# Kernel tuning notes

Measured on AMD Instinct MI355X. Metric: run time of the kernel, lower is better.

The kernel has to match this reference:

```python
"""Hybrid decoder layer (Hymba-style parallel head groups) with macaron SwiGLU FFNs and memory cross-attention.

Inputs:
  x         (BATCH, SEQ, D_MODEL) float32   residual stream
  mem       (BATCH, MEM_LEN, D_MODEL) float32 fixed memory tokens
  positions (BATCH, SEQ) int32               absolute token positions (for rotary)
  per-layer parameters stacked with a leading DEPTH axis, plus a final norm gain.
Output:
  (BATCH, SEQ, D_MODEL) float32

Per layer:
  h = x + 1/2 * SwiGLU_1(RMSNorm(x))
  u = RMSNorm(h); [q|k|v|B|C|xc] = u @ W_in  (one combined projection)
  attention group: sliding-window (128) GQA, rotary q/k, learned per-head sinks, banded 128-blocks
  conv group:      B * causal_depthwise_conv3(C * xc)
  h = h + W_out(concat(RMSNorm(attn), RMSNorm(conv)))
  h = h + CrossAttn(RMSNorm(h), RMSNorm(mem))   (4 heads, 256 memory tokens)
  h = h + 1/2 * SwiGLU_2(RMSNorm(h))
Final RMSNorm.
"""
import jax, jax.numpy as jnp
from jax import lax

D_MODEL = 1024
BATCH = 4
SEQ = 8192
DEPTH = 1

HEAD_DIM = 64
N_Q_HEADS = 8
N_KV_HEADS = 2
Q_PER_KV = N_Q_HEADS // N_KV_HEADS
ATTN_WIDTH = N_Q_HEADS * HEAD_DIM
KV_WIDTH = N_KV_HEADS * HEAD_DIM
WINDOW = 128
BLOCK = 128
ROPE_THETA = 10000.0
CONV_WIDTH = D_MODEL - ATTN_WIDTH
CONV_KSIZE = 3
MIX_WIDTH = ATTN_WIDTH + CONV_WIDTH
IN_COLS = ATTN_WIDTH + 2 * KV_WIDTH + 3 * CONV_WIDTH
D_FF = 2816
FFN_RESIDUAL_WEIGHT = 0.5
MEM_LEN = 256
X_HEADS = 4
X_HEAD_DIM = D_MODEL // X_HEADS

RMS_EPS = 1e-5
NEG_INF = -1e30
MAX_POS_OFFSET = 4096


def rms_norm(x, gain):
    xf = x.astype(jnp.float32)
    y = xf * lax.rsqrt(jnp.mean(xf * xf, axis=-1, keepdims=True) + RMS_EPS)
    return (y * gain.astype(jnp.float32)).astype(x.dtype)


def swiglu(u, w_in, w_out):
    gate, up = jnp.split(u @ w_in, 2, axis=-1)
    return (jax.nn.silu(gate) * up) @ w_out


def rope(t, positions):
    half = HEAD_DIM // 2
    inv_freq = ROPE_THETA ** (-jnp.arange(half, dtype=jnp.float32) / half)
    ang = positions.astype(jnp.float32)[..., None] * inv_freq
    cos = jnp.cos(ang)[:, :, None, :]
    sin = jnp.sin(ang)[:, :, None, :]
    tf = t.astype(jnp.float32)
    t1, t2 = tf[..., :half], tf[..., half:]
    out = jnp.concatenate([t1 * cos - t2 * sin, t2 * cos + t1 * sin], axis=-1)
    return out.astype(t.dtype)


def sliding_window_attention(q, k, v, sinks):
    b, s = q.shape[0], q.shape[1]
    nb = s // BLOCK
    qb = q.reshape(b, nb, BLOCK, N_KV_HEADS, Q_PER_KV, HEAD_DIM)
    kb = k.reshape(b, nb, BLOCK, N_KV_HEADS, HEAD_DIM)
    vb = v.reshape(b, nb, BLOCK, N_KV_HEADS, HEAD_DIM)

    def band(t):
        prev = jnp.pad(t, ((0, 0), (1, 0), (0, 0), (0, 0), (0, 0)))[:, :-1]
        return jnp.concatenate([prev, t], axis=2)

    k_band, v_band = band(kb), band(vb)
    scores = jnp.einsum('bnqhgd,bnkhd->bnhgqk', qb, k_band).astype(jnp.float32) * (HEAD_DIM ** -0.5)
    qi = jnp.arange(BLOCK)[:, None]
    ki = jnp.arange(2 * BLOCK)[None, :]
    rel = BLOCK + qi - ki
    in_window = (rel >= 0) & (rel < WINDOW)
    blk = jnp.arange(nb)[:, None, None]
    valid = in_window[None] & ((blk > 0) | (ki[None] >= BLOCK))
    scores = jnp.where(valid[None, :, None, None], scores, NEG_INF)
    sink = sinks.astype(jnp.float32).reshape(N_KV_HEADS, Q_PER_KV)[None, None, :, :, None, None]
    sink = jnp.broadcast_to(sink, scores.shape[:-1] + (1,))
    probs = jax.nn.softmax(jnp.concatenate([scores, sink], axis=-1), axis=-1)[..., :-1]
    out = jnp.einsum('bnhgqk,bnkhd->bnqhgd', probs.astype(v.dtype), v_band)
    return out.reshape(b, s, ATTN_WIDTH)


def short_gated_conv(xc, gate_b, gate_c, conv_w):
    z = gate_c * xc
    rhs = conv_w[:, None, :].astype(z.dtype)
    conv = lax.conv_general_dilated(z, rhs, window_strides=(1,), padding=[(CONV_KSIZE - 1, 0)],
                                    dimension_numbers=('NWC', 'WIO', 'NWC'),
                                    feature_group_count=CONV_WIDTH)
    return gate_b * conv


def memory_cross_attention(u, mem_n, w_xq, w_xkv, w_xo):
    b, s, _ = u.shape
    m = mem_n.shape[1]
    q = (u @ w_xq).reshape(b, s, X_HEADS, X_HEAD_DIM)
    k, v = jnp.split(mem_n @ w_xkv, 2, axis=-1)
    k = k.reshape(b, m, X_HEADS, X_HEAD_DIM)
    v = v.reshape(b, m, X_HEADS, X_HEAD_DIM)
    scores = jnp.einsum('bshd,bmhd->bhsm', q, k).astype(jnp.float32) * (X_HEAD_DIM ** -0.5)
    probs = jax.nn.softmax(scores, axis=-1)
    o = jnp.einsum('bhsm,bmhd->bshd', probs.astype(v.dtype), v).reshape(b, s, D_MODEL)
    return o @ w_xo


def setup_inputs(seed: int = 0) -> dict:
    key = jax.random.key(seed)
    ks = jax.random.split(key, 24)
    f32 = jnp.float32

    def w(k, shape, fan_in):
        return jax.random.normal(k, shape, f32) * (fan_in ** -0.5)

    def gain(k, shape):
        return 1.0 + 0.02 * jax.random.normal(k, shape, f32)

    x = jax.random.normal(ks[0], (BATCH, SEQ, D_MODEL), f32)
    mem = jax.random.normal(ks[1], (BATCH, MEM_LEN, D_MODEL), f32)
    offsets = jax.random.randint(ks[2], (BATCH, 1), 0, MAX_POS_OFFSET, dtype=jnp.int32)
    positions = (jnp.arange(SEQ, dtype=jnp.int32)[None, :] + offsets).astype(jnp.int32)
    return {
        "x": x,
        "mem": mem,
        "positions": positions,
        "g_ffn1": gain(ks[3], (DEPTH, D_MODEL)),
        "w_ffn1_in": w(ks[4], (DEPTH, D_MODEL, 2 * D_FF), D_MODEL),
        "w_ffn1_out": w(ks[5], (DEPTH, D_FF, D_MODEL), D_FF),
        "g_mix": gain(ks[6], (DEPTH, D_MODEL)),
        "w_mix_in": w(ks[7], (DEPTH, D_MODEL, IN_COLS), D_MODEL),
        "sinks": 0.5 * jax.random.normal(ks[8], (DEPTH, N_Q_HEADS), f32),
        "conv_w": w(ks[9], (DEPTH, CONV_KSIZE, CONV_WIDTH), CONV_KSIZE),
        "g_attn_out": gain(ks[10], (DEPTH, ATTN_WIDTH)),
        "g_conv_out": gain(ks[11], (DEPTH, CONV_WIDTH)),
        "w_mix_out": w(ks[12], (DEPTH, MIX_WIDTH, D_MODEL), MIX_WIDTH),
        "g_mem": gain(ks[13], (DEPTH, D_MODEL)),
        "g_xattn": gain(ks[14], (DEPTH, D_MODEL)),
        "w_xq": w(ks[15], (DEPTH, D_MODEL, D_MODEL), D_MODEL),
        "w_xkv": w(ks[16], (DEPTH, D_MODEL, 2 * D_MODEL), D_MODEL),
        "w_xo": w(ks[17], (DEPTH, D_MODEL, D_MODEL), D_MODEL),
        "g_ffn2": gain(ks[18], (DEPTH, D_MODEL)),
        "w_ffn2_in": w(ks[19], (DEPTH, D_MODEL, 2 * D_FF), D_MODEL),
        "w_ffn2_out": w(ks[20], (DEPTH, D_FF, D_MODEL), D_FF),
        "g_final": gain(ks[21], (D_MODEL,)),
    }


def reference(x, mem, positions, g_ffn1, w_ffn1_in, w_ffn1_out, g_mix, w_mix_in, sinks, conv_w,
              g_attn_out, g_conv_out, w_mix_out, g_mem, g_xattn, w_xq, w_xkv, w_xo,
              g_ffn2, w_ffn2_in, w_ffn2_out, g_final):
    b, s, _ = x.shape
    h = x
    for l in range(DEPTH):
        h = h + FFN_RESIDUAL_WEIGHT * swiglu(rms_norm(h, g_ffn1[l]), w_ffn1_in[l], w_ffn1_out[l])

        u = rms_norm(h, g_mix[l])
        proj = u @ w_mix_in[l]
        o0 = ATTN_WIDTH
        o1 = o0 + KV_WIDTH
        o2 = o1 + KV_WIDTH
        o3 = o2 + CONV_WIDTH
        o4 = o3 + CONV_WIDTH
        q = rope(proj[..., :o0].reshape(b, s, N_Q_HEADS, HEAD_DIM), positions)
        k = rope(proj[..., o0:o1].reshape(b, s, N_KV_HEADS, HEAD_DIM), positions)
        v = proj[..., o1:o2].reshape(b, s, N_KV_HEADS, HEAD_DIM)
        gate_b = proj[..., o2:o3]
        gate_c = proj[..., o3:o4]
        xc = proj[..., o4:]

        attn = sliding_window_attention(q, k, v, sinks[l])
        conv = short_gated_conv(xc, gate_b, gate_c, conv_w[l])
        mixed = jnp.concatenate([rms_norm(attn, g_attn_out[l]), rms_norm(conv, g_conv_out[l])], axis=-1)
        h = h + mixed @ w_mix_out[l]

        h = h + memory_cross_attention(rms_norm(h, g_xattn[l]), rms_norm(mem, g_mem[l]),
                                       w_xq[l], w_xkv[l], w_xo[l])

        h = h + FFN_RESIDUAL_WEIGHT * swiglu(rms_norm(h, g_ffn2[l]), w_ffn2_in[l], w_ffn2_out[l])
    return rms_norm(h, g_final)
```

## Files before the change

kernel.hip:

```cpp
#include <hip/hip_runtime.h>
#include <hip/hip_cooperative_groups.h>
#include <cstdio>
#include <cstdint>
#include <cmath>

constexpr int DM = 1024, NB = 4, SEQ = 8192, T = NB * SEQ;
constexpr int HD = 64, NQH = 8, NKVH = 2, AW = 512, KVW = 128, WINDOW = 128, BLK = 128;
constexpr int CW = 512, INC = 2304, DFF = 2816, MEML = 256, XH = 4, XHD = 256, MROWS = NB * MEML;
constexpr float RMS_EPS = 1e-5f;
constexpr float LOG2E = 1.4426950408889634f;
constexpr float QSCALE = 0.125f * LOG2E;
constexpr float XSCALE = 0.0625f * LOG2E;

typedef unsigned short bf16_t;
__host__ __device__ __forceinline__ unsigned f2bf(float f) { unsigned u = __builtin_bit_cast(unsigned, f); return (u + 0x7fffu + ((u >> 16) & 1u)) >> 16; }
__host__ __device__ __forceinline__ float bf2f(unsigned h) { return __builtin_bit_cast(float, (h & 0xffffu) << 16); }

constexpr size_t MiB = 1u << 20;
constexpr size_t WS_CTL = 0;
constexpr size_t WS_W1I = 1 * MiB, WS_W1O = 12 * MiB, WS_WMI = 18 * MiB, WS_WMO = 23 * MiB, WS_WXQ = 25 * MiB, WS_WXKV = 27 * MiB, WS_WXO = 31 * MiB, WS_W2I = 33 * MiB, WS_W2O = 44 * MiB;
constexpr size_t WS_ROPE = 50 * MiB;
constexpr size_t WS_SS = 58 * MiB;
constexpr size_t WS_SSMEM = 68 * MiB;
constexpr size_t WS_GMO = 68 * MiB + 512 * 1024;
constexpr size_t WS_MEMB = 69 * MiB;
constexpr size_t WS_KVM = 71 * MiB;
constexpr size_t WS_HB = 76 * MiB;
constexpr size_t WS_G = 140 * MiB;
constexpr size_t WS_Q = 140 * MiB, WS_K = 172 * MiB, WS_V = 180 * MiB, WS_GB = 188 * MiB, WS_Z = 220 * MiB, WS_MIXED = 252 * MiB;
constexpr size_t WS_XQ = 140 * MiB, WS_XO = 204 * MiB;
constexpr size_t WS_END = 316 * MiB;
constexpr size_t WS_TMP = 316 * MiB;
constexpr size_t WS_NEED = 508 * MiB;
__host__ __device__ __forceinline__ size_t ws_ss(int i) { return WS_SS + (size_t)i * 2 * MiB; }
namespace pg8 {
#define PG8_LAS __attribute__((address_space(3)))
typedef unsigned short bf16_t;
typedef short bf16x8 __attribute__((ext_vector_type(8)));
typedef float f32x4 __attribute__((ext_vector_type(4)));
typedef unsigned u32x4 __attribute__((ext_vector_type(4)));
constexpr int BM = 256, BK = 64, HALF = 128, HTB = HALF * BK * 2  , STAGE_BYTES = 8 * HTB, NXCD = 8, WGM = 8;

__host__ __device__ __forceinline__ int lds_byte(int r, int c) { const int st = (r >> 4) * 2 + (c >> 5), rr = r & 15, cc = c & 31, ob = rr * 64 + cc * 2; return st * 1024 + (ob ^ (((ob >> 9) & 1) << 5)); }
__host__ __device__ __forceinline__ void stage_rc(int b, int& R, int& C) { const int st = b / 1024, sb = b % 1024, swz = sb ^ (((sb >> 9) & 1) << 5); R = (st >> 1) * 16 + swz / 64; C = (st & 1) * 32 + (swz % 64) / 2; }
__host__ __device__ __forceinline__ int perm32(int rho) { const int n = rho >> 4, i = rho & 15; return 8 * (i >> 2) + 4 * n + (i & 3); }

struct Unit { int pm, pn; };
struct Gemm { const bf16_t* A; const bf16_t* Bt; int M, N, K; };

struct StaticOrder {
    int nM, nN, nwg, G, c;
    __host__ __device__ void init(int M, int N, int G_, int c_) { nM = M / BM; nN = N / BM; nwg = nM * nN; G = G_; c = c_; }
    __host__ __device__ bool next(int i, Unit& u) const {
        const long L = (long)i * G + c; if (L >= nwg) return false;
        int wgid = (int)L; { const int q = nwg / NXCD, r = nwg % NXCD, xcd = wgid % NXCD, off = wgid / NXCD; wgid = (xcd < r ? xcd * (q + 1) : r * (q + 1) + (xcd - r) * q) + off; }
        const int nig = WGM * nN, gid = wgid / nig, fm = gid * WGM, gsz = (nM - fm) < WGM ? (nM - fm) : WGM;
        u.pm = fm + ((wgid % nig) % gsz); u.pn = (wgid % nig) / gsz; return true;
    }
    __device__ __forceinline__ void a_ready(const Unit&) const {}
    __device__ __forceinline__ void done(const Unit&) const {}
};
typedef float f32x2c_t __attribute__((ext_vector_type(2))); typedef __bf16 bf16x2c_t __attribute__((ext_vector_type(2)));
__device__ __forceinline__ unsigned cvt_pk_bf16(float lo, float hi) { f32x2c_t v = {lo, hi}; bf16x2c_t b = __builtin_convertvector(v, bf16x2c_t); return __builtin_bit_cast(unsigned, b); }
typedef float f32x2 __attribute__((ext_vector_type(2)));
template <class Epi, class Sched, bool ALIGN_EPI = false, bool SP2 = false>
__device__ __forceinline__ void gemm_phase(PG8_LAS unsigned char* lds, const Gemm g, const Sched& S, const Epi& E) {
    const int tid = threadIdx.x, wid = __builtin_amdgcn_readfirstlane(tid >> 6), lane = tid & 63, wr = wid >> 2, wc = wid & 3, fr = lane & 15, fq = lane >> 4;
    const int K = g.K, nt = K / BK;
    unsigned voffA[2], voffB[2];
#pragma unroll
    for (int i = 0; i < 2; ++i) { int R, C; stage_rc(tid * 16 + i * 8192, R, C); const int Rb = Epi::PERM ? ((R & ~31) + perm32(R & 31)) : R;
        voffA[i] = (unsigned)(R * K + C) * 2u; voffB[i] = (unsigned)(Rb * K + C) * 2u; }
    const size_t kstep = (size_t)(BK * 2);
    const size_t hstep = (size_t)HALF * K * 2;
    const size_t tstep = 2 * hstep;
    const unsigned ldsw = (unsigned)wid * 1024u;
    const int aoff = lds_byte(wr * 64 + fr, fq * 8), boff = lds_byte(wc * 32 + fr, fq * 8);
#define PG8_SA(b, h) (((b) * 2 + (h)) * HTB)
#define PG8_SB(b, h) ((4 + (b) * 2 + (h)) * HTB)
#define PG8_STAGE(bufoff, gbase, voff) do { _Pragma("unroll") for (int _i = 0; _i < 2; ++_i) \
        __builtin_amdgcn_global_load_lds((const unsigned*)((const char*)(gbase) + (voff)[_i]), (PG8_LAS unsigned*)(lds + (bufoff) + ldsw + _i * 8192), 16, 0, 0); } while (0)
#define PG8_LDA(dst, b, h) do { _Pragma("unroll") for (int m = 0; m < 4; ++m) _Pragma("unroll") for (int k = 0; k < 2; ++k) dst[m][k] = *(const PG8_LAS bf16x8*)(lds + PG8_SA(b, h) + aoff + m * 2048 + k * 1024); } while (0)
#define PG8_LDB(dst, b, h) do { _Pragma("unroll") for (int n = 0; n < 2; ++n) _Pragma("unroll") for (int k = 0; k < 2; ++k) dst[n][k] = *(const PG8_LAS bf16x8*)(lds + PG8_SB(b, h) + boff + n * 2048 + k * 1024); } while (0)
#define PG8_MMA(ai, bj, At, Bt) do { __builtin_amdgcn_s_setprio(1); _Pragma("unroll") for (int m = 0; m < 4; ++m) _Pragma("unroll") for (int n = 0; n < 2; ++n) _Pragma("unroll") for (int k = 0; k < 2; ++k) \
        acc[ai][bj][m][n] = __builtin_amdgcn_mfma_f32_16x16x32_bf16(Bt[n][k], At[m][k], acc[ai][bj][m][n], 0, 0, 0); __builtin_amdgcn_s_setprio(0); } while (0)
#define PG8_WAIT_V(n) asm volatile("s_waitcnt vmcnt(" #n ")" ::: "memory")
#define PG8_WAIT_L(n) asm volatile("s_waitcnt lgkmcnt(" #n ")" ::: "memory")
#define PG8_BAR __builtin_amdgcn_s_barrier()
#define PG8_SCHED __builtin_amdgcn_sched_barrier(0)
    Unit cur, nxt; int ui = 0;
    if (!S.next(0, cur)) return;
    f32x4 acc[2][2][4][2];
#pragma unroll
    for (int a = 0; a < 2; ++a)
#pragma unroll
        for (int b = 0; b < 2; ++b)
#pragma unroll
            for (int m = 0; m < 4; ++m)
#pragma unroll
                for (int n = 0; n < 2; ++n) acc[a][b][m][n] = (f32x4){0.f, 0.f, 0.f, 0.f};
    bf16x8 At[4][2], B0[2][2], B1[2][2];
    const char* cA = (const char*)g.A + (size_t)cur.pm * tstep; const char* cB = (const char*)g.Bt + (size_t)cur.pn * tstep;
    S.a_ready(cur);
    if constexpr (SP2) {
        PG8_STAGE(PG8_SB(0, 0), cB, voffB); PG8_STAGE(PG8_SB(0, 1), cB + hstep, voffB); PG8_STAGE(PG8_SA(0, 0), cA, voffA); PG8_STAGE(PG8_SA(0, 1), cA + hstep, voffA);
        if (wr == 1) PG8_BAR;
        PG8_WAIT_V(2); PG8_BAR;
        PG8_STAGE(PG8_SB(1, 0), cB + kstep, voffB); PG8_STAGE(PG8_SA(1, 0), cA + kstep, voffA); PG8_STAGE(PG8_SB(1, 1), cB + hstep + kstep, voffB);
        PG8_WAIT_V(6); PG8_BAR;
    } else {
        PG8_STAGE(PG8_SB(0, 0), cB, voffB); PG8_STAGE(PG8_SA(0, 0), cA, voffA); PG8_STAGE(PG8_SB(0, 1), cB + hstep, voffB); PG8_STAGE(PG8_SA(0, 1), cA + hstep, voffA);
        if (wr == 1) PG8_BAR;
        PG8_WAIT_V(4); PG8_BAR;
        PG8_STAGE(PG8_SB(1, 0), cB + kstep, voffB); PG8_STAGE(PG8_SA(1, 0), cA + kstep, voffA); PG8_STAGE(PG8_SB(1, 1), cB + hstep + kstep, voffB);
        PG8_WAIT_V(6); PG8_BAR;
    }
    for (;;) {
        const bool has_next = S.next(ui + 1, nxt);
        const char* nA = has_next ? (const char*)g.A + (size_t)nxt.pm * tstep : cA; const char* nB = has_next ? (const char*)g.Bt + (size_t)nxt.pn * tstep : cB;
        for (int t = 0; t < nt; t += 2) {
            const bool last = (t == nt - 2);
            const char* a1 = cA + (size_t)(t + 1) * kstep;
            const char* a2 = last ? nA : cA + (size_t)(t + 2) * kstep; const char* b2 = last ? nB : cB + (size_t)(t + 2) * kstep;
            const char* a3 = a2 + kstep; const char* b3 = b2 + kstep;
            if (last && has_next) S.a_ready(nxt);
            if constexpr (SP2) {
            PG8_LDB(B0, 0, 0); PG8_LDB(B1, 0, 1); PG8_SCHED; PG8_LDA(At, 0, 0); PG8_STAGE(PG8_SA(1, 1), a1 + hstep, voffA);
            PG8_WAIT_V(8); PG8_WAIT_L(0); PG8_BAR; PG8_MMA(0, 0, At, B0); PG8_MMA(0, 1, At, B1); PG8_BAR; PG8_SCHED;
            PG8_LDA(At, 0, 1); PG8_STAGE(PG8_SB(0, 0), b2, voffB); PG8_STAGE(PG8_SB(0, 1), b2 + hstep, voffB); PG8_STAGE(PG8_SA(0, 0), a2, voffA);
            PG8_WAIT_V(8); PG8_WAIT_L(0); PG8_BAR; PG8_MMA(1, 0, At, B0); PG8_MMA(1, 1, At, B1); PG8_BAR; PG8_SCHED;
            PG8_LDB(B0, 1, 0); PG8_LDB(B1, 1, 1); PG8_SCHED; PG8_LDA(At, 1, 0); PG8_STAGE(PG8_SA(0, 1), a2 + hstep, voffA);
            PG8_WAIT_V(8); PG8_WAIT_L(0); PG8_BAR; PG8_MMA(0, 0, At, B0); PG8_MMA(0, 1, At, B1); PG8_BAR; PG8_SCHED;
            PG8_LDA(At, 1, 1); PG8_STAGE(PG8_SB(1, 0), b3, voffB); PG8_STAGE(PG8_SB(1, 1), b3 + hstep, voffB); PG8_STAGE(PG8_SA(1, 0), a3, voffA);
            PG8_WAIT_V(8); PG8_WAIT_L(0); PG8_BAR; PG8_MMA(1, 0, At, B0); PG8_MMA(1, 1, At, B1); PG8_BAR; PG8_SCHED;
            } else {
            PG8_LDB(B0, 0, 0); PG8_SCHED; PG8_LDA(At, 0, 0); PG8_STAGE(PG8_SA(1, 1), a1 + hstep, voffA);
            PG8_WAIT_L(8); PG8_BAR; PG8_WAIT_L(0); PG8_MMA(0, 0, At, B0); PG8_BAR; PG8_SCHED;
            PG8_LDB(B1, 0, 1); PG8_STAGE(PG8_SB(0, 0), b2, voffB);
            PG8_BAR; PG8_WAIT_L(0); PG8_MMA(0, 1, At, B1); PG8_BAR;
            PG8_LDA(At, 0, 1); PG8_STAGE(PG8_SA(0, 0), a2, voffA);
            PG8_BAR; PG8_WAIT_L(0); PG8_MMA(1, 0, At, B0); PG8_BAR; PG8_SCHED;
            PG8_STAGE(PG8_SB(0, 1), b2 + hstep, voffB);
            PG8_WAIT_V(6); PG8_BAR; PG8_MMA(1, 1, At, B1); PG8_BAR;
            PG8_LDB(B0, 1, 0); PG8_SCHED; PG8_LDA(At, 1, 0); PG8_STAGE(PG8_SA(0, 1), a2 + hstep, voffA);
            PG8_WAIT_L(8); PG8_BAR; PG8_WAIT_L(0); PG8_MMA(0, 0, At, B0); PG8_BAR; PG8_SCHED;
            PG8_LDB(B1, 1, 1); PG8_STAGE(PG8_SB(1, 0), b3, voffB);
            PG8_BAR; PG8_WAIT_L(0); PG8_MMA(0, 1, At, B1); PG8_BAR;
            PG8_LDA(At, 1, 1); PG8_STAGE(PG8_SA(1, 0), a3, voffA);
            PG8_BAR; PG8_WAIT_L(0); PG8_MMA(1, 0, At, B0); PG8_BAR; PG8_SCHED;
            PG8_STAGE(PG8_SB(1, 1), b3 + hstep, voffB);
            PG8_WAIT_V(6); PG8_BAR; PG8_MMA(1, 1, At, B1); PG8_BAR;
            }
        }
        if constexpr (ALIGN_EPI) { if (wr == 0) PG8_BAR; }
        if constexpr (!Epi::AFTER_DRAIN) { E(acc, cur, wr, wc, fr, fq); S.done(cur); }
        if (!has_next) break;
#pragma unroll
        for (int a = 0; a < 2; ++a)
#pragma unroll
            for (int b = 0; b < 2; ++b)
#pragma unroll
                for (int m = 0; m < 4; ++m)
#pragma unroll
                    for (int n = 0; n < 2; ++n) acc[a][b][m][n] = (f32x4){0.f, 0.f, 0.f, 0.f};
        cur = nxt; cA = nA; cB = nB; ++ui;
        if constexpr (ALIGN_EPI) { if (wr == 1) PG8_BAR; }
    }
    PG8_WAIT_V(0);
    if constexpr (!ALIGN_EPI) { if (wr == 0) PG8_BAR; }
    PG8_BAR;
    if constexpr (Epi::AFTER_DRAIN) { E.fused(acc, cur, wr, wc, fr, fq, lds, wid, lane); S.done(cur); }
#undef PG8_SA
#undef PG8_SB
#undef PG8_STAGE
#undef PG8_LDA
#undef PG8_LDB
#undef PG8_MMA
#undef PG8_WAIT_V
#undef PG8_WAIT_L
#undef PG8_BAR
#undef PG8_SCHED
}

__device__ __forceinline__ float row_rstd(const float* ssp, int row, int fq) {
    const f32x4 p = *(const f32x4*)(ssp + (size_t)row * 16 + 4 * fq);
    float s = (p[0] + p[1]) + (p[2] + p[3]);
    s += __shfl_xor(s, 16); s += __shfl_xor(s, 32);
    return __builtin_amdgcn_rsqf(s * (1.0f / 1024.0f) + 1e-5f);
}
__device__ __forceinline__ u32x4 pack8(const float (&o)[8]) { u32x4 w; w.x = cvt_pk_bf16(o[0], o[1]); w.y = cvt_pk_bf16(o[2], o[3]); w.z = cvt_pk_bf16(o[4], o[5]); w.w = cvt_pk_bf16(o[6], o[7]); return w; }

struct EpiSwiGLU {
    static constexpr bool PERM = true, AFTER_DRAIN = false;
    bf16_t* G; const float* ssp;
    __device__ __forceinline__ void operator()(const f32x4 (&acc)[2][2][4][2], const Unit& u, int wr, int wc, int fr, int fq) const {
        const int row0 = u.pm * BM + wr * 64 + fr, col0 = u.pn * HALF + wc * 32 + 8 * fq;
#pragma unroll
        for (int ai = 0; ai < 2; ++ai)
#pragma unroll
            for (int m = 0; m < 4; ++m) {
                const int row = row0 + ai * HALF + m * 16; const float r = row_rstd(ssp, row, fq); float o[8];
#pragma unroll
                for (int n = 0; n < 2; ++n)
#pragma unroll
                    for (int e = 0; e < 4; ++e) { const float g = acc[ai][0][m][n][e] * r, up = acc[ai][1][m][n][e] * r;
                        o[4 * n + e] = g * __builtin_amdgcn_rcpf(1.0f + __builtin_amdgcn_exp2f(g * -1.4426950408889634f)) * up; }
                *(u32x4*)(G + (size_t)row * 2816 + col0) = pack8(o);
            }
    }
};
template <bool F32IN> struct EpiResid {
    static constexpr bool PERM = true, AFTER_DRAIN = false;
    const float* hin32; bf16_t* hb; float* ssp; float w;
    __device__ __forceinline__ void operator()(const f32x4 (&acc)[2][2][4][2], const Unit& u, int wr, int wc, int fr, int fq) const {
        const int row0 = u.pm * BM + wr * 64 + fr, col0 = u.pn * BM + wc * 32 + 8 * fq;
#pragma unroll
        for (int ai = 0; ai < 2; ++ai)
#pragma unroll
            for (int m = 0; m < 4; ++m) {
                const int row = row0 + ai * HALF + m * 16; float ss = 0.f;
#pragma unroll
                for (int bj = 0; bj < 2; ++bj) { const size_t off = (size_t)row * 1024 + col0 + bj * HALF;
                    f32x4 a0, a1;
                    if (F32IN) { a0 = *(const f32x4*)(hin32 + off); a1 = *(const f32x4*)(hin32 + off + 4); }
                    else { const u32x4 hv = *(const u32x4*)(hb + off);
                        a0 = (f32x4){__builtin_bit_cast(float, hv.x << 16), __builtin_bit_cast(float, hv.x & 0xffff0000u), __builtin_bit_cast(float, hv.y << 16), __builtin_bit_cast(float, hv.y & 0xffff0000u)};
                        a1 = (f32x4){__builtin_bit_cast(float, hv.z << 16), __builtin_bit_cast(float, hv.z & 0xffff0000u), __builtin_bit_cast(float, hv.w << 16), __builtin_bit_cast(float, hv.w & 0xffff0000u)}; }
                    const f32x4 v0 = a0 + acc[ai][bj][m][0] * w, v1 = a1 + acc[ai][bj][m][1] * w;
                    u32x4 pk; pk.x = cvt_pk_bf16(v0[0], v0[1]); pk.y = cvt_pk_bf16(v0[2], v0[3]); pk.z = cvt_pk_bf16(v1[0], v1[1]); pk.w = cvt_pk_bf16(v1[2], v1[3]);
                    *(u32x4*)(hb + off) = pk;
                    ss += (v0[0] * v0[0] + v0[1] * v0[1]) + (v0[2] * v0[2] + v0[3] * v0[3]) + (v1[0] * v1[0] + v1[1] * v1[1]) + (v1[2] * v1[2] + v1[3] * v1[3]); }
                ss += __shfl_xor(ss, 16); ss += __shfl_xor(ss, 32);
                if (fq == 0) ssp[(size_t)row * 16 + u.pn * 4 + wc] = ss;
                if (m & 1) asm volatile("" ::: "memory");
            }
    }
};
struct EpiMixIn {
    static constexpr bool PERM = true, AFTER_DRAIN = false;
    const float* ssp; const float* rope; bf16_t* Q; bf16_t* K; bf16_t* V; bf16_t* GB; bf16_t* Z;
    __device__ __forceinline__ void operator()(const f32x4 (&acc)[2][2][4][2], const Unit& u, int wr, int wc, int fr, int fq) const {
        const int row0 = u.pm * BM + wr * 64 + fr, pn = u.pn;
#pragma unroll
        for (int ai = 0; ai < 2; ++ai)
#pragma unroll
            for (int m = 0; m < 4; ++m) {
                const int row = row0 + ai * HALF + m * 16; const float r = row_rstd(ssp, row, fq);
                if (pn < 3) {
                    float t1[8], t2[8];
#pragma unroll
                    for (int n = 0; n < 2; ++n)
#pragma unroll
                        for (int e = 0; e < 4; ++e) { t1[4 * n + e] = acc[ai][0][m][n][e] * r; t2[4 * n + e] = acc[ai][1][m][n][e] * r; }
                    if (pn < 2 || wc < 2) {
                        const f32x4* rp = (const f32x4*)(rope + ((size_t)row * 32 + 8 * fq) * 2);
#pragma unroll
                        for (int i = 0; i < 4; ++i) { const f32x4 cs = rp[i];
                            { const float a = t1[2 * i], b = t2[2 * i]; t1[2 * i] = a * cs[0] - b * cs[1]; t2[2 * i] = b * cs[0] + a * cs[1]; }
                            { const float a = t1[2 * i + 1], b = t2[2 * i + 1]; t1[2 * i + 1] = a * cs[2] - b * cs[3]; t2[2 * i + 1] = b * cs[2] + a * cs[3]; } }
                    }
                    bf16_t* dst; float sc = 1.0f;
                    if (pn < 2) { dst = Q + (size_t)row * 512 + (4 * pn + wc) * 64 + 8 * fq; sc = 0.125f * 1.4426950408889634f; }
                    else if (wc < 2) dst = K + (size_t)row * 128 + wc * 64 + 8 * fq;
                    else dst = V + (size_t)row * 128 + (wc - 2) * 64 + 8 * fq;
#pragma unroll
                    for (int i = 0; i < 8; ++i) { t1[i] *= sc; t2[i] *= sc; }
                    *(u32x4*)dst = pack8(t1); *(u32x4*)(dst + 32) = pack8(t2);
                } else if (pn < 5) {
#pragma unroll
                    for (int bj = 0; bj < 2; ++bj) { float o[8];
#pragma unroll
                        for (int n = 0; n < 2; ++n)
#pragma unroll
                            for (int e = 0; e < 4; ++e) o[4 * n + e] = acc[ai][bj][m][n][e] * r;
                        *(u32x4*)(GB + (size_t)row * 512 + (pn - 3) * 256 + bj * HALF + wc * 32 + 8 * fq) = pack8(o); }
                } else {
                    float o[8];
#pragma unroll
                    for (int n = 0; n < 2; ++n)
#pragma unroll
                        for (int e = 0; e < 4; ++e) o[4 * n + e] = (acc[ai][0][m][n][e] * r) * (acc[ai][1][m][n][e] * r);
                    *(u32x4*)(Z + (size_t)row * 512 + (pn - 5) * HALF + wc * 32 + 8 * fq) = pack8(o);
                }
            }
    }
};
struct EpiScale {
    static constexpr bool PERM = true, AFTER_DRAIN = false;
    bf16_t* O; int ldo; const float* ssp; float scale;
    __device__ __forceinline__ void operator()(const f32x4 (&acc)[2][2][4][2], const Unit& u, int wr, int wc, int fr, int fq) const {
        const int row0 = u.pm * BM + wr * 64 + fr, col0 = u.pn * BM + wc * 32 + 8 * fq;
#pragma unroll
        for (int ai = 0; ai < 2; ++ai)
#pragma unroll
            for (int m = 0; m < 4; ++m) {
                const int row = row0 + ai * HALF + m * 16; const float r = row_rstd(ssp, row, fq) * scale;
#pragma unroll
                for (int bj = 0; bj < 2; ++bj) { float o[8];
#pragma unroll
                    for (int n = 0; n < 2; ++n)
#pragma unroll
                        for (int e = 0; e < 4; ++e) o[4 * n + e] = acc[ai][bj][m][n][e] * r;
                    *(u32x4*)(O + (size_t)row * ldo + col0 + bj * HALF) = pack8(o); }
            }
    }
};
struct ListOrder {
    int idx0, cnt, nN;
    __device__ bool next(int i, Unit& u) const { if (i >= cnt) return false; const int id = idx0 + i; u.pm = id / nN; u.pn = id % nN; return true; }
    __device__ __forceinline__ void a_ready(const Unit&) const {}
    __device__ __forceinline__ void done(const Unit&) const {}
};
}
namespace cg = cooperative_groups;
#define LAS __attribute__((address_space(3)))
#define GAS __attribute__((address_space(1)))
typedef unsigned v4u __attribute__((ext_vector_type(4)));
typedef unsigned v2u __attribute__((ext_vector_type(2)));
typedef float f32x4 __attribute__((ext_vector_type(4)));
typedef float f32x16 __attribute__((ext_vector_type(16)));
typedef short bf16x8 __attribute__((ext_vector_type(8)));
typedef short s16x4 __attribute__((ext_vector_type(4)));
#define LDS_WAIT() asm volatile("s_waitcnt lgkmcnt(0)" ::: "memory")
constexpr int NWAVES = 8, NTHR = 512;
constexpr int RING_BYTES = 131072, XTRA_OFF = RING_BYTES, LDS_BYTES = 147456;
constexpr int NPH = 12;

struct Args {
    const float* x; const float* mem; const int* pos; const float* g_ffn1; const float* w_ffn1_in; const float* w_ffn1_out; const float* g_mix; const float* w_mix_in;
    const float* sinks; const float* conv_w; const float* g_attn_out; const float* g_conv_out; const float* w_mix_out; const float* g_mem; const float* g_xattn;
    const float* w_xq; const float* w_xkv; const float* w_xo; const float* g_ffn2; const float* w_ffn2_in; const float* w_ffn2_out; const float* g_final;
    float* out; unsigned char* ws; int ph_lo, ph_hi;
};
__device__ __forceinline__ unsigned pk2(float lo, float hi) { return f2bf(lo) | (f2bf(hi) << 16); }
typedef float f32x2_t __attribute__((ext_vector_type(2))); typedef __bf16 bf16x2_t __attribute__((ext_vector_type(2)));
__device__ __forceinline__ unsigned cvtpk(float lo, float hi) { f32x2_t v = {lo, hi}; bf16x2_t b = __builtin_convertvector(v, bf16x2_t); return __builtin_bit_cast(unsigned, b); }
__device__ __forceinline__ float wave_sum(float v) {
#pragma unroll
    for (int o = 1; o < 64; o <<= 1) v += __shfl_xor(v, o);
    return v;
}
__device__ __forceinline__ int rowmap(int mode, int n0) {
    if (mode == 1) { const int bj = n0 >= DFF ? 1 : 0, jj = n0 - bj * DFF; return 256 * (jj >> 7) + 128 * bj + (jj & 127); }
    if (mode == 2) {
        if (n0 < 512) { const int hd = n0 >> 6, bj = (n0 >> 5) & 1; return 256 * (hd >> 2) + 128 * bj + 32 * (hd & 3); }
        if (n0 < 768) { const int c = n0 - 512, sl = c >> 6, bj = (c >> 5) & 1; return 512 + 128 * bj + 32 * sl; }
        if (n0 < 1280) return n0;
        const int c = n0 - 1280, bj = c >= 512 ? 1 : 0, cc = c - 512 * bj; return 1280 + 256 * (cc >> 7) + 128 * bj + (cc & 127);
    }
    return n0;
}
__device__ __forceinline__ void p0_transpose_item(const float* W, const float* gain, const float* gain2, int K, int N, bf16_t* WT, int mode, LAS float* scr, int item, int lane) {
    const int nblk = N / 32, kb = item / nblk, nb = item % nblk, k0 = 64 * kb, n0 = 32 * nb;
#pragma unroll 8
    for (int i = 0; i < 32; ++i) { const int kk = 2 * i + (lane >> 5), k = k0 + kk; float g = 1.0f; if (gain) g = (gain2 && k >= 512) ? gain2[k - 512] : gain[k];
        scr[kk * 33 + (lane & 31)] = W[(size_t)k * N + n0 + (lane & 31)] * g; }
    LDS_WAIT(); asm volatile("" ::: "memory");
    const int c = lane & 7, r0 = rowmap(mode, n0);
#pragma unroll
    for (int j = 0; j < 4; ++j) { const int n = (lane >> 3) + 8 * j; const LAS float* s = scr + (8 * c) * 33 + n;
        v4u o; o.x = pk2(s[0 * 33], s[1 * 33]); o.y = pk2(s[2 * 33], s[3 * 33]); o.z = pk2(s[4 * 33], s[5 * 33]); o.w = pk2(s[6 * 33], s[7 * 33]);
        *(v4u*)(WT + (size_t)(r0 + n) * K + k0 + 8 * c) = o; }
    LDS_WAIT(); asm volatile("" ::: "memory");
}
__device__ __forceinline__ void stats_row(const float* xrow, bf16_t* orow, float* ssrow, int lane) {
    const f32x4* xr = (const f32x4*)xrow + lane; f32x4 v[4]; float s = 0.f;
#pragma unroll
    for (int j = 0; j < 4; ++j) { v[j] = xr[64 * j]; s += (v[j].x * v[j].x + v[j].y * v[j].y) + (v[j].z * v[j].z + v[j].w * v[j].w); }
    s = wave_sum(s);
    v2u* o8 = (v2u*)orow + lane;
#pragma unroll
    for (int j = 0; j < 4; ++j) { v2u w; w.x = cvtpk(v[j].x, v[j].y); w.y = cvtpk(v[j].z, v[j].w); o8[64 * j] = w; }
    if (lane < 16) ssrow[lane] = lane == 0 ? s : 0.f;
}
__device__ __forceinline__ void phase_prep(const Args& a, LAS unsigned char* lds, int G, int vcu) {
    const int tid = threadIdx.x, lane = tid & 63, wave = __builtin_amdgcn_readfirstlane(tid >> 6);
    LAS float* scr = (LAS float*)(lds + wave * 16384);
    const int gw = vcu * NWAVES + wave, NGW = G * NWAVES;
    unsigned char* ws = a.ws;
    constexpr int I_FI = (DM / 64) * (2 * DFF / 32), I_FO = (DFF / 64) * (DM / 32), I_MI = (DM / 64) * (INC / 32), I_SQ = (DM / 64) * (DM / 32), I_KV = (DM / 64) * (2 * DM / 32);
    constexpr int NITEMS = 2 * I_FI + 2 * I_FO + I_MI + 3 * I_SQ + I_KV;
    for (int it = gw; it < NITEMS; it += NGW) {
        int r = it;
        if (r < I_FI) { p0_transpose_item(a.w_ffn1_in, a.g_ffn1, nullptr, DM, 2 * DFF, (bf16_t*)(ws + WS_W1I), 1, scr, r, lane); continue; } r -= I_FI;
        if (r < I_FI) { p0_transpose_item(a.w_ffn2_in, a.g_ffn2, nullptr, DM, 2 * DFF, (bf16_t*)(ws + WS_W2I), 1, scr, r, lane); continue; } r -= I_FI;
        if (r < I_FO) { p0_transpose_item(a.w_ffn1_out, nullptr, nullptr, DFF, DM, (bf16_t*)(ws + WS_W1O), 0, scr, r, lane); continue; } r -= I_FO;
        if (r < I_FO) { p0_transpose_item(a.w_ffn2_out, nullptr, nullptr, DFF, DM, (bf16_t*)(ws + WS_W2O), 0, scr, r, lane); continue; } r -= I_FO;
        if (r < I_MI) { p0_transpose_item(a.w_mix_in, a.g_mix, nullptr, DM, INC, (bf16_t*)(ws + WS_WMI), 2, scr, r, lane); continue; } r -= I_MI;
        if (r < I_SQ) { p0_transpose_item(a.w_mix_out, a.g_attn_out, a.g_conv_out, DM, DM, (bf16_t*)(ws + WS_WMO), 0, scr, r, lane); continue; } r -= I_SQ;
        if (r < I_SQ) { p0_transpose_item(a.w_xq, a.g_xattn, nullptr, DM, DM, (bf16_t*)(ws + WS_WXQ), 0, scr, r, lane); continue; } r -= I_SQ;
        if (r < I_SQ) { p0_transpose_item(a.w_xo, nullptr, nullptr, DM, DM, (bf16_t*)(ws + WS_WXO), 0, scr, r, lane); continue; } r -= I_SQ;
        p0_transpose_item(a.w_xkv, a.g_mem, nullptr, DM, 2 * DM, (bf16_t*)(ws + WS_WXKV), 0, scr, r, lane);
    }
    for (int m = gw; m < T + MROWS; m += NGW) {
        if (m < T) stats_row(a.x + (size_t)m * DM, (bf16_t*)(ws + WS_HB) + (size_t)m * DM, (float*)(ws + ws_ss(0)) + (size_t)m * 16, lane);
        else { const int r = m - T; stats_row(a.mem + (size_t)r * DM, (bf16_t*)(ws + WS_MEMB) + (size_t)r * DM, (float*)(ws + WS_SSMEM) + (size_t)r * 16, lane); }
    }
    float* rope = (float*)(ws + WS_ROPE);
    for (int i = (vcu * NTHR + tid); i < T * 32; i += G * NTHR) {
        const int row = i >> 5, d = i & 31;
        const double invf = exp2(-(double)d * (13.287712379549449 / 32.0));
        const double ang = (double)a.pos[row] * invf;
        const double kq = rint(ang * 0.15915494309189535); const double y = fma(-kq, 6.283185307179586, ang) - kq * 2.4492935982947064e-16;
        const float yf = (float)y;
        *(float2*)(rope + (size_t)i * 2) = make_float2(cosf(yf), sinf(yf));
    }
}
__device__ __forceinline__ int crow(int r, int hi) { return (r & 3) + 8 * (r >> 2) + 4 * hi; }
__device__ __forceinline__ s16x4 vtr(const LAS unsigned char* p) { typedef short v4i16_t __attribute__((ext_vector_type(4))); return __builtin_bit_cast(s16x4, __builtin_amdgcn_ds_read_tr16_b64_v4i16((LAS v4i16_t*)p)); }
#define MFMA32(A, B, C) __builtin_amdgcn_mfma_f32_32x32x16_bf16((A), (B), (C), 0, 0, 0)
__device__ __forceinline__ f32x16 mfma32z(bf16x8 a, bf16x8 b) { f32x16 r = __builtin_amdgcn_mfma_f32_32x32x16_bf16(a, b, f32x16{}, 0, 0, 0); asm volatile("" : "+v"(r) : "v"(a), "v"(b)); return r; }
__device__ __forceinline__ void phase_swa(const Args& a, LAS unsigned char* lds, int G, int vcu) {
    const int tid = threadIdx.x, lane = tid & 63, r32 = lane & 31, hi = lane >> 5, wid = __builtin_amdgcn_readfirstlane(tid >> 6);
    unsigned char* ws = a.ws;
    const bf16_t* Q = (const bf16_t*)(ws + WS_Q); const bf16_t* Kg = (const bf16_t*)(ws + WS_K); const bf16_t* Vg = (const bf16_t*)(ws + WS_V);
    const bf16_t* GB = (const bf16_t*)(ws + WS_GB); const bf16_t* Z = (const bf16_t*)(ws + WS_Z); bf16_t* MX = (bf16_t*)(ws + WS_MIXED);
    LAS float* SSX = (LAS float*)(lds + XTRA_OFF);
    const float sink2 = a.sinks[wid] * LOG2E;
    const int kvh = wid >> 2;
    for (int unit = vcu; unit < NB * (SEQ / BLK); unit += G) {
        const int b = unit / (SEQ / BLK), blk = unit % (SEQ / BLK); const size_t t0 = (size_t)b * SEQ + (size_t)blk * BLK;
#pragma unroll
        for (int kh = 0; kh < 2; ++kh)
#pragma unroll
            for (int kt = 0; kt < 4; ++kt) {
                v4u kv = (v4u){0u, 0u, 0u, 0u}, vv = (v4u){0u, 0u, 0u, 0u};
                if (blk > 0 || kt >= 2) {
                    const size_t kr = t0 - 128 + 64 * kt;
                    kv = *(const v4u*)(Kg + (kr + lane) * KVW + kh * 64 + wid * 8);
                    vv = *(const v4u*)(Vg + (kr + 16 * (wid & 3) + (lane >> 2)) * KVW + kh * 64 + (wid >> 2) * 32 + (lane & 3) * 8);
                }
                *(LAS v4u*)(lds + (kh * 4 + kt) * 8192 + wid * 1024 + lane * 16) = kv;
                *(LAS v4u*)(lds + 65536 + (kh * 4 + kt) * 8192 + wid * 1024 + lane * 16) = vv;
            }
        __syncthreads();
#pragma unroll
        for (int half = 0; half < 2; ++half) {
        v2u opk[2][2][4];
#pragma unroll
        for (int q2 = 0; q2 < 2; ++q2) { const int qs = 2 * half + q2;
            const bf16_t* Qw = Q + (t0 + 32 * qs + r32) * AW + wid * 64;
            bf16x8 qr[4];
#pragma unroll
            for (int d0 = 0; d0 < 4; ++d0) qr[d0] = *(const bf16x8*)(Qw + d0 * 16 + hi * 8);
            const int T0 = qs >> 1;
            f32x16 p[3][2];
#pragma unroll
            for (int i = 0; i < 3; ++i) {
                const LAS unsigned char* kb = lds + (kvh * 4 + T0 + i) * 8192 + hi * 1024 + r32 * 16;
#pragma unroll
                for (int d0 = 0; d0 < 4; ++d0) {
                    const bf16x8 b0 = *(const LAS bf16x8*)(kb + d0 * 2048), b1 = *(const LAS bf16x8*)(kb + d0 * 2048 + 512);
                    if (d0 == 0) { p[i][0] = mfma32z(b0, qr[0]); p[i][1] = mfma32z(b1, qr[0]); }
                    else { p[i][0] = MFMA32(b0, qr[d0], p[i][0]); p[i][1] = MFMA32(b1, qr[d0], p[i][1]); }
                }
            }
            const int qi = 32 * qs + r32; float mx = sink2;
#pragma unroll
            for (int i = 0; i < 3; ++i)
#pragma unroll
                for (int h2 = 0; h2 < 2; ++h2)
#pragma unroll
                    for (int r = 0; r < 16; ++r) { const int ki = 64 * (T0 + i) + 32 * h2 + crow(r, hi);
                        const bool ok = (ki > qi) && (ki <= qi + 128) && (blk > 0 || ki >= 128);
                        const float s = ok ? p[i][h2][r] : -1e30f; p[i][h2][r] = s; mx = fmaxf(mx, s); }
            mx = fmaxf(mx, __shfl_xor(mx, 32));
            float l = 0.f;
#pragma unroll
            for (int i = 0; i < 3; ++i)
#pragma unroll
                for (int h2 = 0; h2 < 2; ++h2)
#pragma unroll
                    for (int r = 0; r < 16; ++r) { const float e = __builtin_amdgcn_exp2f(p[i][h2][r] - mx); p[i][h2][r] = e; l += e; }
            l += __shfl_xor(l, 32); l += __builtin_amdgcn_exp2f(sink2 - mx);
            const float rl = 1.0f / l;
            f32x16 oT[2];
#pragma unroll
            for (int i = 0; i < 3; ++i) {
                const LAS unsigned char* vp = lds + 65536 + (kvh * 4 + T0 + i) * 8192 + ((lane >> 4) & 1) * 32 + (lane & 3) * 8 + (4 * hi + ((lane & 15) >> 2)) * 64;
#pragma unroll
                for (int ks = 0; ks < 4; ++ks) {
                    const f32x16& ps = p[i][ks >> 1]; const int rb = (ks & 1) * 8;
                    v4u pw; pw.x = cvtpk(ps[rb + 0], ps[rb + 1]); pw.y = cvtpk(ps[rb + 2], ps[rb + 3]); pw.z = cvtpk(ps[rb + 4], ps[rb + 5]); pw.w = cvtpk(ps[rb + 6], ps[rb + 7]);
                    const bf16x8 pf = __builtin_bit_cast(bf16x8, pw);
#pragma unroll
                    for (int d0 = 0; d0 < 2; ++d0) {
                        const s16x4 lo = vtr(vp + d0 * 4096 + ks * 1024), hh = vtr(vp + d0 * 4096 + ks * 1024 + 512);
                        const bf16x8 vf = (bf16x8){lo[0], lo[1], lo[2], lo[3], hh[0], hh[1], hh[2], hh[3]};
                        if (i == 0 && ks == 0) oT[d0] = mfma32z(vf, pf); else oT[d0] = MFMA32(vf, pf, oT[d0]);
                    }
                }
            }
            float ss = 0.f;
#pragma unroll
            for (int d0 = 0; d0 < 2; ++d0)
#pragma unroll
                for (int r = 0; r < 16; ++r) { const float o = oT[d0][r] * rl; oT[d0][r] = o; ss += o * o; }
            ss += __shfl_xor(ss, 32);
            if (hi == 0) SSX[(32 * qs + r32) * 8 + wid] = ss;
#pragma unroll
            for (int d0 = 0; d0 < 2; ++d0)
#pragma unroll
                for (int g = 0; g < 4; ++g) { v2u w; w.x = cvtpk(oT[d0][4 * g], oT[d0][4 * g + 1]); w.y = cvtpk(oT[d0][4 * g + 2], oT[d0][4 * g + 3]); opk[q2][d0][g] = w; }
        }
        __syncthreads();
#pragma unroll
        for (int q2 = 0; q2 < 2; ++q2) { const int qs = 2 * half + q2;
            const f32x4 s0 = *(const LAS f32x4*)(SSX + (32 * qs + r32) * 8), s1 = *(const LAS f32x4*)(SSX + (32 * qs + r32) * 8 + 4);
            const float tot = ((s0[0] + s0[1]) + (s0[2] + s0[3])) + ((s1[0] + s1[1]) + (s1[2] + s1[3]));
            const float ra = __builtin_amdgcn_rsqf(tot * (1.0f / AW) + RMS_EPS);
            bf16_t* dst = MX + (t0 + 32 * qs + r32) * DM + wid * 64 + 4 * hi;
#pragma unroll
            for (int d0 = 0; d0 < 2; ++d0)
#pragma unroll
                for (int g = 0; g < 4; ++g) { const v2u w = opk[q2][d0][g]; v2u o;
                    o.x = cvtpk(bf2f(w.x) * ra, bf2f(w.x >> 16) * ra); o.y = cvtpk(bf2f(w.y) * ra, bf2f(w.y >> 16) * ra);
                    *(v2u*)(dst + 32 * d0 + 8 * g) = o; }
        }
        }
        {
            const int c0 = 8 * lane; float cw[3][8];
#pragma unroll
            for (int j = 0; j < 3; ++j) { const f32x4 w0 = *(const f32x4*)(a.conv_w + j * CW + c0), w1 = *(const f32x4*)(a.conv_w + j * CW + c0 + 4);
                cw[j][0] = w0[0]; cw[j][1] = w0[1]; cw[j][2] = w0[2]; cw[j][3] = w0[3]; cw[j][4] = w1[0]; cw[j][5] = w1[1]; cw[j][6] = w1[2]; cw[j][7] = w1[3]; }
            const size_t tw = t0 + 16 * wid; const int s0 = blk * BLK + 16 * wid;
            v4u z2 = (v4u){0u, 0u, 0u, 0u}, z1 = (v4u){0u, 0u, 0u, 0u};
            if (s0 >= 2) z2 = *(const v4u*)(Z + (tw - 2) * CW + c0);
            if (s0 >= 1) z1 = *(const v4u*)(Z + (tw - 1) * CW + c0);
            for (int tt = 0; tt < 16; ++tt) {
                const v4u z0 = *(const v4u*)(Z + (tw + tt) * CW + c0), gb = *(const v4u*)(GB + (tw + tt) * CW + c0);
                float y[8]; float ss = 0.f;
#pragma unroll
                for (int e = 0; e < 4; ++e) {
                    const unsigned a2 = z2[e], a1 = z1[e], a0 = z0[e], gg = gb[e];
                    const float ylo = (cw[0][2 * e] * bf2f(a2) + cw[1][2 * e] * bf2f(a1) + cw[2][2 * e] * bf2f(a0)) * bf2f(gg);
                    const float yhi = (cw[0][2 * e + 1] * bf2f(a2 >> 16) + cw[1][2 * e + 1] * bf2f(a1 >> 16) + cw[2][2 * e + 1] * bf2f(a0 >> 16)) * bf2f(gg >> 16);
                    y[2 * e] = ylo; y[2 * e + 1] = yhi; ss += ylo * ylo + yhi * yhi;
                }
                ss = wave_sum(ss); const float rc = __builtin_amdgcn_rsqf(ss * (1.0f / CW) + RMS_EPS);
                v4u o; o.x = cvtpk(y[0] * rc, y[1] * rc); o.y = cvtpk(y[2] * rc, y[3] * rc); o.z = cvtpk(y[4] * rc, y[5] * rc); o.w = cvtpk(y[6] * rc, y[7] * rc);
                *(v4u*)(MX + (tw + tt) * DM + AW + c0) = o;
                z2 = z1; z1 = z0;
            }
        }
        __syncthreads();
    }
}
__device__ __forceinline__ void phase_xattn(const Args& a, LAS unsigned char* lds, int G, int vcu) {
    const int tid0 = threadIdx.x, wid = __builtin_amdgcn_readfirstlane(tid0 >> 6);
    unsigned char* ws = a.ws;
    const bf16_t* XQ = (const bf16_t*)(ws + WS_XQ); const bf16_t* KVM = (const bf16_t*)(ws + WS_KVM); bf16_t* XO = (bf16_t*)(ws + WS_XO);
    for (int unit = vcu; unit < (T / 256) * XH; unit += G) {
        int tid = tid0; asm volatile("" : "+v"(tid));
        const int lane = tid & 63, r32 = lane & 31, hi = lane >> 5;
        const int pm = unit / XH, h = unit % XH; const size_t t0 = (size_t)pm * 256; const int b = (int)(t0 / SEQ);
        const bf16_t* Kh = KVM + (size_t)(b * MEML) * 2 * DM + h * XHD; const bf16_t* Vh = Kh + DM;
        {   const int mq = tid >> 5, c = tid & 31;
            const unsigned loff = (unsigned)(mq * (2 * DM * 2) + c * 16);
            LAS unsigned char* d0p = lds + mq * 512 + ((c ^ mq) << 4); LAS unsigned char* d1p = lds + mq * 512 + (((c ^ mq) ^ 16) << 4);
#pragma unroll
            for (int i = 0; i < 16; ++i) { GAS const char* bp = (GAS const char*)Kh + (size_t)i * (16 * 2 * DM * 2); asm("" : "+s"(bp)); const v4u v = *(GAS const v4u*)(bp + loff); *(LAS v4u*)(((i & 1) ? d1p : d0p) + i * 8192) = v; } }
        const bf16_t* Qw = XQ + (t0 + 32 * wid + r32) * DM + h * XHD + hi * 8;
        __syncthreads();
        v4u pw[16]; float l = 0.f, m_run = -1e30f, f0 = 1.0f;
#pragma unroll
        for (int ps = 0; ps < 2; ++ps) {
            __builtin_amdgcn_sched_barrier(0);
            bf16x8 qc[4], qn[4];
#pragma unroll
            for (int dd = 0; dd < 4; ++dd) qc[dd] = *(const bf16x8*)(Qw + dd * 16);
            f32x16 p[4];
#pragma unroll
            for (int g = 0; g < 4; ++g) {
                if (g < 3) {
#pragma unroll
                    for (int dd = 0; dd < 4; ++dd) qn[dd] = *(const bf16x8*)(Qw + (4 * g + 4 + dd) * 16);
                }
#pragma unroll
                for (int dd = 0; dd < 4; ++dd) {
                    const int d0 = 4 * g + dd; unsigned ab = (unsigned)(ps * 65536 + r32 * 512 + (((2 * d0 + hi) ^ r32) << 4));
                    asm volatile("" : "+v"(ab));
#pragma unroll
                    for (int j = 0; j < 4; ++j) { const bf16x8 kf = *(const LAS bf16x8*)(lds + ab + j * 16384); if (d0 == 0) p[j] = mfma32z(kf, qc[0]); else p[j] = MFMA32(kf, qc[dd], p[j]); }
                }
                __builtin_amdgcn_sched_barrier(0);
#pragma unroll
                for (int dd = 0; dd < 4; ++dd) qc[dd] = qn[dd];
            }
            __builtin_amdgcn_sched_barrier(0);
            float mx = -1e30f;
#pragma unroll
            for (int j = 0; j < 4; ++j)
#pragma unroll
                for (int r = 0; r < 16; ++r) mx = fmaxf(mx, p[j][r]);
            mx = fmaxf(mx, __shfl_xor(mx, 32));
            const float mnew = fmaxf(m_run, mx);
            if (ps == 1) { f0 = __builtin_amdgcn_exp2f(m_run - mnew); l *= f0; }
            m_run = mnew;
            float ls = 0.f;
#pragma unroll
            for (int j = 0; j < 4; ++j) {
#pragma unroll
                for (int r = 0; r < 16; ++r) { const float e = __builtin_amdgcn_exp2f(p[j][r] - mnew); p[j][r] = e; ls += e; }
                v4u w0, w1;
                w0.x = cvtpk(p[j][0], p[j][1]); w0.y = cvtpk(p[j][2], p[j][3]); w0.z = cvtpk(p[j][4], p[j][5]); w0.w = cvtpk(p[j][6], p[j][7]);
                w1.x = cvtpk(p[j][8], p[j][9]); w1.y = cvtpk(p[j][10], p[j][11]); w1.z = cvtpk(p[j][12], p[j][13]); w1.w = cvtpk(p[j][14], p[j][15]);
                pw[8 * ps + 2 * j] = w0; pw[8 * ps + 2 * j + 1] = w1;
                __builtin_amdgcn_sched_barrier(0);
            }
            l += ls;
            __builtin_amdgcn_sched_barrier(0);
        }
        l += __shfl_xor(l, 32); const float rl = 1.0f / l;
        __syncthreads();
        {   const int mq = tid >> 5, c = tid & 31;
            const unsigned loff = (unsigned)(mq * (2 * DM * 2) + c * 16); LAS unsigned char* dp = lds + (c >> 2) * 16384 + mq * 64 + (c & 3) * 16;
#pragma unroll
            for (int i = 0; i < 16; ++i) { GAS const char* bp = (GAS const char*)Vh + (size_t)i * (16 * 2 * DM * 2); asm("" : "+s"(bp)); const v4u v = *(GAS const v4u*)(bp + loff); *(LAS v4u*)(dp + i * 1024) = v; } }
        __syncthreads();
        const LAS unsigned char* vp = lds + ((lane >> 4) & 1) * 32 + (lane & 3) * 8 + (4 * hi + ((lane & 15) >> 2)) * 64;
        bf16_t* dst = XO + (t0 + 32 * wid + r32) * DM + h * XHD + 4 * hi;
#pragma unroll
        for (int db = 0; db < 8; ++db) {
            f32x16 o;
            unsigned vb = (unsigned)(db * 16384); asm volatile("" : "+v"(vb));
#pragma unroll
            for (int ks = 0; ks < 16; ++ks) {
                const s16x4 lo = vtr(vp + vb + ks * 1024), hh = vtr(vp + vb + ks * 1024 + 512);
                const bf16x8 vf = (bf16x8){lo[0], lo[1], lo[2], lo[3], hh[0], hh[1], hh[2], hh[3]};
                if (ks == 0) o = mfma32z(vf, __builtin_bit_cast(bf16x8, pw[0])); else o = MFMA32(vf, __builtin_bit_cast(bf16x8, pw[ks]), o);
                if (ks == 7) {
#pragma unroll
                    for (int r = 0; r < 16; ++r) o[r] *= f0;
                }
            }
#pragma unroll
            for (int g = 0; g < 4; ++g) { v2u w; w.x = cvtpk(o[4 * g] * rl, o[4 * g + 1] * rl); w.y = cvtpk(o[4 * g + 2] * rl, o[4 * g + 3] * rl); *(v2u*)(dst + 32 * db + 8 * g) = w; }
        }
        __syncthreads();
    }
}
__device__ __forceinline__ void phase_final(const Args& a, int G, int vcu) {
    const int tid = threadIdx.x, lane = tid & 63, wave = tid >> 6;
    const float* ssp = (const float*)(a.ws + ws_ss(4)); const bf16_t* HB = (const bf16_t*)(a.ws + WS_HB);
    f32x4 gv[4];
#pragma unroll
    for (int j = 0; j < 2; ++j) { gv[2 * j] = *(const f32x4*)(a.g_final + 512 * j + 8 * lane); gv[2 * j + 1] = *(const f32x4*)(a.g_final + 512 * j + 8 * lane + 4); }
    for (int m = vcu * NWAVES + wave; m < T; m += G * NWAVES) {
        const f32x4 p0 = *(const f32x4*)(ssp + (size_t)m * 16), p1 = *(const f32x4*)(ssp + (size_t)m * 16 + 4), p2 = *(const f32x4*)(ssp + (size_t)m * 16 + 8), p3 = *(const f32x4*)(ssp + (size_t)m * 16 + 12);
        const float s = (((p0[0] + p0[1]) + (p0[2] + p0[3])) + ((p1[0] + p1[1]) + (p1[2] + p1[3]))) + (((p2[0] + p2[1]) + (p2[2] + p2[3])) + ((p3[0] + p3[1]) + (p3[2] + p3[3])));
        const float r = 1.0f / sqrtf(s * (1.0f / DM) + RMS_EPS);
#pragma unroll
        for (int j = 0; j < 2; ++j) { const v4u hv = *(const v4u*)(HB + (size_t)m * DM + 512 * j + 8 * lane);
            f32x4 o0 = (f32x4){bf2f(hv.x), bf2f(hv.x >> 16), bf2f(hv.y), bf2f(hv.y >> 16)}, o1 = (f32x4){bf2f(hv.z), bf2f(hv.z >> 16), bf2f(hv.w), bf2f(hv.w >> 16)};
            o0 = o0 * r * gv[2 * j]; o1 = o1 * r * gv[2 * j + 1];
            float* op = a.out + (size_t)m * DM + 512 * j + 8 * lane; *(f32x4*)op = o0; *(f32x4*)(op + 4) = o1; }
    }
}
#define XB_TMO      128
#define XB_XCNT(j)  (256  + 64 * (j))
#define XB_XSUB(j)  (1280 + 64 * (j))
#define XB_XGEN(j)  (2304 + 64 * (j))
#define XB_TOP      3328
#define XB_TOPGEN   3392
#define XCD_BAR_WORDS 3456
#define XB_SPIN_CAP (1u << 18)

__device__ __forceinline__ unsigned xb_ld(unsigned* p)              { return __hip_atomic_load(p, __ATOMIC_RELAXED, __HIP_MEMORY_SCOPE_AGENT); }
__device__ __forceinline__ unsigned xb_add(unsigned* p, unsigned v) { return __hip_atomic_fetch_add(p, v, __ATOMIC_RELAXED, __HIP_MEMORY_SCOPE_AGENT); }
__device__ __forceinline__ unsigned xb_xcc_id() { return (unsigned)__builtin_amdgcn_s_getreg((3 << 11) | 20) & 0xFu; }
#define XB_SPIN(cond, bar) do { unsigned _sp = 0; while (cond) { __builtin_amdgcn_s_sleep(1); \
    if ((++_sp & 255u) == 0u) { if (xb_ld(&(bar)[XB_TMO])) break; if (_sp > XB_SPIN_CAP) { atomicAdd(&(bar)[XB_TMO], 1u); break; } } } } while (0)

struct XcdBarrier {
    unsigned* bar; unsigned x;
    volatile LAS unsigned* st;
};

__device__ __forceinline__ XcdBarrier xcd_barrier_post(unsigned* bar, volatile LAS unsigned* st) {
    XcdBarrier b; b.bar = bar; b.x = xb_xcc_id(); b.st = st;
    if (threadIdx.x == 0) (void)xb_add(&bar[XB_XCNT(b.x)], 1u);
    return b;
}
__device__ __forceinline__ void xcd_barrier_complete(unsigned* bar, unsigned x, unsigned& nloc, unsigned& nx) {
    const unsigned G = gridDim.x * gridDim.y * gridDim.z;
    unsigned sum, cnt, mine, sp = 0u;
    for (;;) {
        sum = 0u; cnt = 0u; mine = 0u;
#pragma unroll
        for (unsigned j = 0; j < 16; ++j) { const unsigned c = xb_ld(&bar[XB_XCNT(j)]); sum += c; cnt += (c > 0u) ? 1u : 0u; mine = (j == x) ? c : mine; }
        if (sum == G) break;
        __builtin_amdgcn_s_sleep(1);
        if ((++sp & 255u) == 0u) { if (xb_ld(&bar[XB_TMO])) break; if (sp > XB_SPIN_CAP) { atomicAdd(&bar[XB_TMO], 1u); break; } }
    }
    nloc = mine > 0u ? mine : 1u; nx = cnt > 0u ? cnt : 1u;
}

__device__ __forceinline__ void xcd_barrier(const XcdBarrier& b) {
    asm volatile("s_waitcnt vmcnt(0)" ::: "memory");
    __syncthreads();
    if (threadIdx.x == 0) {
        unsigned* bar = b.bar;
        __builtin_amdgcn_s_waitcnt(0);
        unsigned nloc = b.st[0], nx = b.st[1];
        if (nloc == 0u) { xcd_barrier_complete(bar, b.x, nloc, nx); b.st[0] = nloc; b.st[1] = nx; }
        const unsigned old = xb_add(&bar[XB_XSUB(b.x)], 1u);
        const unsigned gen = old / nloc;
        if (old + 1u == (gen + 1u) * nloc) {
            __builtin_amdgcn_fence(__ATOMIC_RELEASE, "agent");
            asm volatile("s_waitcnt vmcnt(0)" ::: "memory");
            const unsigned og = xb_add(&bar[XB_TOP], 1u);
            const unsigned tg = og / nx;
            if (og + 1u == (tg + 1u) * nx) xb_add(&bar[XB_TOPGEN], 1u);
            else XB_SPIN(xb_ld(&bar[XB_TOPGEN]) == tg, bar);
            __builtin_amdgcn_fence(__ATOMIC_ACQUIRE, "agent");
            xb_add(&bar[XB_XGEN(b.x)], 1u);
            asm volatile("s_waitcnt vmcnt(0)" ::: "memory");
        } else {
            XB_SPIN(xb_ld(&bar[XB_XGEN(b.x)]) == gen, bar);
            __builtin_amdgcn_fence(__ATOMIC_ACQUIRE, "agent");
            asm volatile("s_waitcnt vmcnt(0)" ::: "memory");
        }
    }
    __syncthreads();
}

#define GEMM_PHASE(EPI, SCHED, g, S, E) pg8::gemm_phase<EPI, SCHED, true, true>(lds, g, S, E)
__device__ __forceinline__ void ph_ffn_in(LAS unsigned char* lds, unsigned char* ws, int G, int bx, size_t wofs, int ssi) {
    pg8::Gemm g{(const bf16_t*)(ws + WS_HB), (const bf16_t*)(ws + wofs), T, 2 * DFF, DM}; pg8::StaticOrder S; S.init(T, 2 * DFF, G, bx);
    pg8::EpiSwiGLU E{(bf16_t*)(ws + WS_G), (const float*)(ws + ws_ss(ssi))};
    GEMM_PHASE(pg8::EpiSwiGLU, pg8::StaticOrder, g, S, E);
}
template <bool F32IN> __device__ __forceinline__ void ph_resid(LAS unsigned char* lds, unsigned char* ws, int G, int bx, size_t aofs, size_t wofs, int K, const float* hin32, int sso, float w) {
    pg8::Gemm g{(const bf16_t*)(ws + aofs), (const bf16_t*)(ws + wofs), T, DM, K}; pg8::StaticOrder S; S.init(T, DM, G, bx);
    pg8::EpiResid<F32IN> E{hin32, (bf16_t*)(ws + WS_HB), (float*)(ws + ws_ss(sso)), w};
    GEMM_PHASE(pg8::EpiResid<F32IN>, pg8::StaticOrder, g, S, E);
}
__device__ __forceinline__ void ph_mix_in(LAS unsigned char* lds, unsigned char* ws, int G, int bx) {
    { pg8::Gemm g{(const bf16_t*)(ws + WS_HB), (const bf16_t*)(ws + WS_WMI), T, INC, DM}; pg8::StaticOrder S; S.init(T, INC, G, bx);
      pg8::EpiMixIn E{(const float*)(ws + ws_ss(1)), (const float*)(ws + WS_ROPE), (bf16_t*)(ws + WS_Q), (bf16_t*)(ws + WS_K), (bf16_t*)(ws + WS_V), (bf16_t*)(ws + WS_GB), (bf16_t*)(ws + WS_Z)};
      GEMM_PHASE(pg8::EpiMixIn, pg8::StaticOrder, g, S, E); }
    { int idx0, cnt;
      if (G == 256) { idx0 = bx - 128; cnt = (bx >= 128 && bx < 160) ? 1 : 0; }
      else { const int per = (32 + G - 1) / G; idx0 = bx * per; cnt = idx0 >= 32 ? 0 : (idx0 + per <= 32 ? per : 32 - idx0); }
      pg8::ListOrder S{idx0, cnt, 8};
      pg8::Gemm g{(const bf16_t*)(ws + WS_MEMB), (const bf16_t*)(ws + WS_WXKV), MROWS, 2 * DM, DM};
      pg8::EpiScale E{(bf16_t*)(ws + WS_KVM), 2 * DM, (const float*)(ws + WS_SSMEM), 1.0f};
      GEMM_PHASE(pg8::EpiScale, pg8::ListOrder, g, S, E); }
}
__device__ __forceinline__ void ph_xq(LAS unsigned char* lds, unsigned char* ws, int G, int bx) {
    pg8::Gemm g{(const bf16_t*)(ws + WS_HB), (const bf16_t*)(ws + WS_WXQ), T, DM, DM}; pg8::StaticOrder S; S.init(T, DM, G, bx);
    pg8::EpiScale E{(bf16_t*)(ws + WS_XQ), DM, (const float*)(ws + ws_ss(2)), XSCALE};
    GEMM_PHASE(pg8::EpiScale, pg8::StaticOrder, g, S, E);
}
#ifndef PHMASK
#define PHMASK 0xFFF
#endif
#ifndef REPEAT_PH
#define REPEAT_PH -1
#endif
__global__ void __launch_bounds__(NTHR, 2) mk_fwd(Args a) {
    extern __shared__ __attribute__((aligned(16))) unsigned char lds_raw[];
    LAS unsigned char* lds = (LAS unsigned char*)lds_raw;
    const int G = gridDim.x, bx = blockIdx.x, vcu = (G % 8 == 0) ? (bx % 8) * (G / 8) + bx / 8 : bx;
    unsigned char* ws = a.ws;
    const int lo = a.ph_lo, hi = a.ph_hi;
#define IN(k) (((PHMASK >> (k)) & 1) && lo <= (k) && (k) < hi)
    volatile LAS unsigned* bst = (volatile LAS unsigned*)(lds + XTRA_OFF + 8192);
    if (threadIdx.x < 2) bst[threadIdx.x] = 0u;
    if (bx == 0 && lo == 0) { unsigned* bw = (unsigned*)(ws + WS_CTL); for (int i = threadIdx.x; i < XCD_BAR_WORDS; i += NTHR) bw[i] = 0u; }
    __syncthreads();
    XcdBarrier bar; bar.bar = (unsigned*)(ws + WS_CTL); bar.x = 0; bar.st = bst;
#define SEAM(k) do { if (IN(k) && IN((k) + 1)) xcd_barrier(bar); } while (0)
#define RUN(k, CALL) do { if (IN(k)) { CALL; if (REPEAT_PH == (k)) { xcd_barrier(bar); CALL; } } } while (0)
#ifdef EXTRA_SYNCS
    if (lo > 100) for (int i = 0; i < EXTRA_SYNCS; ++i) cg::this_grid().sync();
#endif
    if (IN(0)) phase_prep(a, lds, G, vcu);
    if (IN(0) && IN(1)) { cg::this_grid().sync(); bar = xcd_barrier_post((unsigned*)(ws + WS_CTL), bst); }
#ifdef EXTRA_SYNCS
    for (int i = 0; i < EXTRA_SYNCS; ++i) xcd_barrier(bar);
#endif
    RUN(1, ph_ffn_in(lds, ws, G, bx, WS_W1I, 0));
    SEAM(1);
    RUN(2, ph_resid<true>(lds, ws, G, bx, WS_G, WS_W1O, DFF, a.x, 1, 0.5f));
    SEAM(2);
    RUN(3, ph_mix_in(lds, ws, G, bx));
    SEAM(3);
    RUN(4, phase_swa(a, lds, G, vcu));
    SEAM(4);
    RUN(5, ph_resid<false>(lds, ws, G, bx, WS_MIXED, WS_WMO, DM, nullptr, 2, 1.0f));
    SEAM(5);
    RUN(6, ph_xq(lds, ws, G, bx));
    SEAM(6);
    RUN(7, phase_xattn(a, lds, G, vcu));
    SEAM(7);
    RUN(8, ph_resid<false>(lds, ws, G, bx, WS_XO, WS_WXO, DM, nullptr, 3, 1.0f));
    SEAM(8);
    RUN(9, ph_ffn_in(lds, ws, G, bx, WS_W2I, 3));
    SEAM(9);
    RUN(10, ph_resid<false>(lds, ws, G, bx, WS_G, WS_W2O, DFF, nullptr, 4, 0.5f));
    SEAM(10);
    RUN(11, phase_final(a, G, vcu));
#undef IN
#undef SEAM
#undef RUN
}
static void fill_args(Args& a, void* const* d_in, void* d_out, void* d_ws) {
    a.x = (const float*)d_in[0]; a.mem = (const float*)d_in[1]; a.pos = (const int*)d_in[2]; a.g_ffn1 = (const float*)d_in[3]; a.w_ffn1_in = (const float*)d_in[4]; a.w_ffn1_out = (const float*)d_in[5];
    a.g_mix = (const float*)d_in[6]; a.w_mix_in = (const float*)d_in[7]; a.sinks = (const float*)d_in[8]; a.conv_w = (const float*)d_in[9]; a.g_attn_out = (const float*)d_in[10]; a.g_conv_out = (const float*)d_in[11];
    a.w_mix_out = (const float*)d_in[12]; a.g_mem = (const float*)d_in[13]; a.g_xattn = (const float*)d_in[14]; a.w_xq = (const float*)d_in[15]; a.w_xkv = (const float*)d_in[16]; a.w_xo = (const float*)d_in[17];
    a.g_ffn2 = (const float*)d_in[18]; a.w_ffn2_in = (const float*)d_in[19]; a.w_ffn2_out = (const float*)d_in[20]; a.g_final = (const float*)d_in[21];
    a.out = (float*)d_out; a.ws = (unsigned char*)d_ws;
}
extern "C" void kernel_launch(void* const* d_in, const int* in_sizes, int n_in, void* d_out, int out_size, void* d_ws, size_t ws_size, hipStream_t stream) {
    if (n_in != 22 || out_size != T * DM || ws_size < WS_END) { fprintf(stderr, "kernel_launch: unexpected shapes (n_in %d out %d ws %zu)\n", n_in, out_size, ws_size); return; }
    static int grid = 0;
    if (grid == 0) {
        int dev = 0, cus = 0, per_cu = 0;
        if (hipFuncSetAttribute((const void*)mk_fwd, hipFuncAttributeMaxDynamicSharedMemorySize, LDS_BYTES) != hipSuccess) { fprintf(stderr, "kernel_launch: hipFuncSetAttribute failed\n"); grid = -1; return; }
        if (hipGetDevice(&dev) != hipSuccess || hipDeviceGetAttribute(&cus, hipDeviceAttributeMultiprocessorCount, dev) != hipSuccess) { fprintf(stderr, "kernel_launch: device query failed\n"); grid = -1; return; }
        if (hipOccupancyMaxActiveBlocksPerMultiprocessor(&per_cu, (const void*)mk_fwd, NTHR, LDS_BYTES) != hipSuccess || per_cu < 1) { fprintf(stderr, "kernel_launch: occupancy query says %d blocks per CU\n", per_cu); grid = -1; return; }
        grid = cus;
    }
    if (grid < 0) return;
    Args a{}; fill_args(a, d_in, d_out, d_ws); a.ph_lo = 0; a.ph_hi = NPH;
    void* args[] = {&a};
    const hipError_t e = hipLaunchCooperativeKernel((const void*)mk_fwd, dim3(grid), dim3(NTHR), args, LDS_BYTES, stream);
    if (e != hipSuccess) fprintf(stderr, "kernel_launch: cooperative launch failed: %s (grid %d)\n", hipGetErrorString(e), grid);
}
```

Baseline: 1.652 ms.

## Quantize both FFN input GEMMs to int8 with per-row and per-column scales

Switches the two SwiGLU input projections from bf16 MFMA to int8 MFMA (16x16x64). Activations get per-row absmax int8 quantization with the RMSNorm factor folded into the row scale. Gain-folded weights get per-column absmax scales, which need a new absmax pass and an extra prep phase. A separate quantization pass over h is added before FFN2, and barrier init moves to a host memset. This halves operand bytes and doubles MFMA throughput for the largest GEMMs, at the cost of extra phases, barriers and int8 rounding error.

Measured after the change: 1.385 ms. -16.1%, faster.

```diff
diff --git a/kernel.hip b/kernel.hip
--- a/kernel.hip
+++ b/kernel.hip
@@ -29,7 +29,11 @@
 constexpr size_t WS_G = 140 * MiB;
 constexpr size_t WS_Q = 140 * MiB, WS_K = 172 * MiB, WS_V = 180 * MiB, WS_GB = 188 * MiB, WS_Z = 220 * MiB, WS_MIXED = 252 * MiB;
 constexpr size_t WS_XQ = 140 * MiB, WS_XO = 204 * MiB;
-constexpr size_t WS_END = 316 * MiB;
+constexpr size_t WS_AQ = 316 * MiB;
+constexpr size_t WS_SCA = 348 * MiB;
+constexpr size_t WS_SW = 349 * MiB;
+constexpr size_t WS_CMAX = 16384;
+constexpr size_t WS_END = 350 * MiB;
 constexpr size_t WS_TMP = 316 * MiB;
 constexpr size_t WS_NEED = 508 * MiB;
 __host__ __device__ __forceinline__ size_t ws_ss(int i) { return WS_SS + (size_t)i * 2 * MiB; }
@@ -63,6 +67,12 @@
 typedef float f32x2c_t __attribute__((ext_vector_type(2))); typedef __bf16 bf16x2c_t __attribute__((ext_vector_type(2)));
 __device__ __forceinline__ unsigned cvt_pk_bf16(float lo, float hi) { f32x2c_t v = {lo, hi}; bf16x2c_t b = __builtin_convertvector(v, bf16x2c_t); return __builtin_bit_cast(unsigned, b); }
 typedef float f32x2 __attribute__((ext_vector_type(2)));
+
+template <bool I8> __device__ __forceinline__ f32x4 mma16(bf16x8 b, bf16x8 a, f32x4 c) {
+    if constexpr (I8) { typedef int i32x4 __attribute__((ext_vector_type(4)));
+        return __builtin_bit_cast(f32x4, __builtin_amdgcn_mfma_i32_16x16x64_i8(__builtin_bit_cast(i32x4, b), __builtin_bit_cast(i32x4, a), __builtin_bit_cast(i32x4, c), 0, 0, 0)); }
+    else return __builtin_amdgcn_mfma_f32_16x16x32_bf16(b, a, c, 0, 0, 0);
+}
 template <class Epi, class Sched, bool ALIGN_EPI = false, bool SP2 = false>
 __device__ __forceinline__ void gemm_phase(PG8_LAS unsigned char* lds, const Gemm g, const Sched& S, const Epi& E) {
     const int tid = threadIdx.x, wid = __builtin_amdgcn_readfirstlane(tid >> 6), lane = tid & 63, wr = wid >> 2, wc = wid & 3, fr = lane & 15, fq = lane >> 4;
@@ -83,7 +93,7 @@
 #define PG8_LDA(dst, b, h) do { _Pragma("unroll") for (int m = 0; m < 4; ++m) _Pragma("unroll") for (int k = 0; k < 2; ++k) dst[m][k] = *(const PG8_LAS bf16x8*)(lds + PG8_SA(b, h) + aoff + m * 2048 + k * 1024); } while (0)
 #define PG8_LDB(dst, b, h) do { _Pragma("unroll") for (int n = 0; n < 2; ++n) _Pragma("unroll") for (int k = 0; k < 2; ++k) dst[n][k] = *(const PG8_LAS bf16x8*)(lds + PG8_SB(b, h) + boff + n * 2048 + k * 1024); } while (0)
 #define PG8_MMA(ai, bj, At, Bt) do { __builtin_amdgcn_s_setprio(1); _Pragma("unroll") for (int m = 0; m < 4; ++m) _Pragma("unroll") for (int n = 0; n < 2; ++n) _Pragma("unroll") for (int k = 0; k < 2; ++k) \
-        acc[ai][bj][m][n] = __builtin_amdgcn_mfma_f32_16x16x32_bf16(Bt[n][k], At[m][k], acc[ai][bj][m][n], 0, 0, 0); __builtin_amdgcn_s_setprio(0); } while (0)
+        acc[ai][bj][m][n] = mma16<Epi::I8>(Bt[n][k], At[m][k], acc[ai][bj][m][n]); __builtin_amdgcn_s_setprio(0); } while (0)
 #define PG8_WAIT_V(n) asm volatile("s_waitcnt vmcnt(" #n ")" ::: "memory")
 #define PG8_WAIT_L(n) asm volatile("s_waitcnt lgkmcnt(" #n ")" ::: "memory")
 #define PG8_BAR __builtin_amdgcn_s_barrier()
@@ -153,7 +163,11 @@
             }
         }
         if constexpr (ALIGN_EPI) { if (wr == 0) PG8_BAR; }
-        if constexpr (!Epi::AFTER_DRAIN) { E(acc, cur, wr, wc, fr, fq); S.done(cur); }
+        if constexpr (!Epi::AFTER_DRAIN) { E(acc, cur, wr, wc, fr, fq);
+#ifdef EPI_TWICE
+            if constexpr (Epi::IDEM) { asm volatile("" ::: "memory"); E(acc, cur, wr, wc, fr, fq); }
+#endif
+            S.done(cur); }
         if (!has_next) break;
 #pragma unroll
         for (int a = 0; a < 2; ++a)
@@ -191,7 +205,7 @@
 __device__ __forceinline__ u32x4 pack8(const float (&o)[8]) { u32x4 w; w.x = cvt_pk_bf16(o[0], o[1]); w.y = cvt_pk_bf16(o[2], o[3]); w.z = cvt_pk_bf16(o[4], o[5]); w.w = cvt_pk_bf16(o[6], o[7]); return w; }
 
 struct EpiSwiGLU {
-    static constexpr bool PERM = true, AFTER_DRAIN = false;
+    static constexpr bool PERM = true, AFTER_DRAIN = false, IDEM = true, I8 = false;
     bf16_t* G; const float* ssp;
     __device__ __forceinline__ void operator()(const f32x4 (&acc)[2][2][4][2], const Unit& u, int wr, int wc, int fr, int fq) const {
         const int row0 = u.pm * BM + wr * 64 + fr, col0 = u.pn * HALF + wc * 32 + 8 * fq;
@@ -209,8 +223,32 @@
             }
     }
 };
+struct EpiSwiGLU8 {
+    static constexpr bool PERM = true, AFTER_DRAIN = false, IDEM = true, I8 = true;
+    bf16_t* G; const float* sca; const float* sw;
+    __device__ __forceinline__ void operator()(const f32x4 (&acc)[2][2][4][2], const Unit& u, int wr, int wc, int fr, int fq) const {
+        const int row0 = u.pm * BM + wr * 64 + fr, col0 = u.pn * HALF + wc * 32 + 8 * fq;
+        float sg[8], su[8];
+        { const float* sp = sw + u.pn * BM + wc * 32 + 8 * fq; const f32x4 g0 = *(const f32x4*)sp, g1 = *(const f32x4*)(sp + 4), u0 = *(const f32x4*)(sp + HALF), u1 = *(const f32x4*)(sp + HALF + 4);
+#pragma unroll
+          for (int e = 0; e < 4; ++e) { sg[e] = g0[e]; sg[4 + e] = g1[e]; su[e] = u0[e]; su[4 + e] = u1[e]; } }
+#pragma unroll
+        for (int ai = 0; ai < 2; ++ai)
+#pragma unroll
+            for (int m = 0; m < 4; ++m) {
+                const int row = row0 + ai * HALF + m * 16; const float r = sca[row]; float o[8];
+#pragma unroll
+                for (int n = 0; n < 2; ++n) { typedef int i32x4 __attribute__((ext_vector_type(4)));
+                    const i32x4 gi = __builtin_bit_cast(i32x4, acc[ai][0][m][n]), ui = __builtin_bit_cast(i32x4, acc[ai][1][m][n]);
+#pragma unroll
+                    for (int e = 0; e < 4; ++e) { const float g = (float)gi[e] * (r * sg[4 * n + e]), up = (float)ui[e] * (r * su[4 * n + e]);
+                        o[4 * n + e] = g * __builtin_amdgcn_rcpf(1.0f + __builtin_amdgcn_exp2f(g * -1.4426950408889634f)) * up; } }
+                *(u32x4*)(G + (size_t)row * 2816 + col0) = pack8(o);
+            }
+    }
+};
 template <bool F32IN> struct EpiResid {
-    static constexpr bool PERM = true, AFTER_DRAIN = false;
+    static constexpr bool PERM = true, AFTER_DRAIN = false, IDEM = F32IN, I8 = false;
     const float* hin32; bf16_t* hb; float* ssp; float w;
     __device__ __forceinline__ void operator()(const f32x4 (&acc)[2][2][4][2], const Unit& u, int wr, int wc, int fr, int fq) const {
         const int row0 = u.pm * BM + wr * 64 + fr, col0 = u.pn * BM + wc * 32 + 8 * fq;
@@ -237,7 +275,7 @@
     }
 };
 struct EpiMixIn {
-    static constexpr bool PERM = true, AFTER_DRAIN = false;
+    static constexpr bool PERM = true, AFTER_DRAIN = false, IDEM = true, I8 = false;
     const float* ssp; const float* rope; bf16_t* Q; bf16_t* K; bf16_t* V; bf16_t* GB; bf16_t* Z;
     __device__ __forceinline__ void operator()(const f32x4 (&acc)[2][2][4][2], const Unit& u, int wr, int wc, int fr, int fq) const {
         const int row0 = u.pm * BM + wr * 64 + fr, pn = u.pn;
@@ -286,7 +324,7 @@
     }
 };
 struct EpiScale {
-    static constexpr bool PERM = true, AFTER_DRAIN = false;
+    static constexpr bool PERM = true, AFTER_DRAIN = false, IDEM = true, I8 = false;
     bf16_t* O; int ldo; const float* ssp; float scale;
     __device__ __forceinline__ void operator()(const f32x4 (&acc)[2][2][4][2], const Unit& u, int wr, int wc, int fr, int fq) const {
         const int row0 = u.pm * BM + wr * 64 + fr, col0 = u.pn * BM + wc * 32 + 8 * fq;
@@ -324,7 +362,7 @@
 #define LDS_WAIT() asm volatile("s_waitcnt lgkmcnt(0)" ::: "memory")
 constexpr int NWAVES = 8, NTHR = 512;
 constexpr int RING_BYTES = 131072, XTRA_OFF = RING_BYTES, LDS_BYTES = 147456;
-constexpr int NPH = 12;
+constexpr int NPH = 14;
 
 struct Args {
     const float* x; const float* mem; const int* pos; const float* g_ffn1; const float* w_ffn1_in; const float* w_ffn1_out; const float* g_mix; const float* w_mix_in;
@@ -373,17 +411,82 @@
     for (int j = 0; j < 4; ++j) { v2u w; w.x = cvtpk(v[j].x, v[j].y); w.y = cvtpk(v[j].z, v[j].w); o8[64 * j] = w; }
     if (lane < 16) ssrow[lane] = lane == 0 ? s : 0.f;
 }
+__device__ __forceinline__ void quant_row_f32(const float* xrow, unsigned char* qrow, float* sca, int lane) {
+    const f32x4* xr = (const f32x4*)xrow + lane; f32x4 v[4]; float s = 0.f, mx = 0.f;
+#pragma unroll
+    for (int j = 0; j < 4; ++j) { v[j] = xr[64 * j]; s += (v[j].x * v[j].x + v[j].y * v[j].y) + (v[j].z * v[j].z + v[j].w * v[j].w);
+        mx = fmaxf(fmaxf(mx, fmaxf(fabsf(v[j].x), fabsf(v[j].y))), fmaxf(fabsf(v[j].z), fabsf(v[j].w))); }
+    s = wave_sum(s);
+#pragma unroll
+    for (int o = 1; o < 64; o <<= 1) mx = fmaxf(mx, __shfl_xor(mx, o));
+    const float inv = mx > 0.f ? 127.0f / mx : 0.f;
+    unsigned* q4 = (unsigned*)qrow + lane;
+#pragma unroll
+    for (int j = 0; j < 4; ++j) { const int q0 = (int)rintf(v[j].x * inv), q1 = (int)rintf(v[j].y * inv), q2 = (int)rintf(v[j].z * inv), q3 = (int)rintf(v[j].w * inv);
+        q4[64 * j] = (unsigned)(q0 & 0xff) | ((unsigned)(q1 & 0xff) << 8) | ((unsigned)(q2 & 0xff) << 16) | ((unsigned)(q3 & 0xff) << 24); }
+    if (lane == 0) *sca = (1.0f / sqrtf(s * (1.0f / DM) + RMS_EPS)) * mx * (1.0f / 127.0f);
+}
+__device__ __forceinline__ void quant_row_bf16(const bf16_t* hrow, unsigned char* qrow, float* sca, int lane) {
+    float v[16]; float s = 0.f, mx = 0.f;
+#pragma unroll
+    for (int j = 0; j < 2; ++j) { const v4u hv = *(const v4u*)(hrow + 512 * j + 8 * lane);
+#pragma unroll
+        for (int e = 0; e < 4; ++e) { v[8 * j + 2 * e] = bf2f(hv[e]); v[8 * j + 2 * e + 1] = bf2f(hv[e] >> 16); } }
+#pragma unroll
+    for (int i = 0; i < 16; ++i) { s += v[i] * v[i]; mx = fmaxf(mx, fabsf(v[i])); }
+    s = wave_sum(s);
+#pragma unroll
+    for (int o = 1; o < 64; o <<= 1) mx = fmaxf(mx, __shfl_xor(mx, o));
+    const float inv = mx > 0.f ? 127.0f / mx : 0.f;
+#pragma unroll
+    for (int j = 0; j < 2; ++j) { v2u w;
+#pragma unroll
+        for (int h2 = 0; h2 < 2; ++h2) { unsigned pk = 0u;
+#pragma unroll
+            for (int e = 0; e < 4; ++e) pk |= ((unsigned)((int)rintf(v[8 * j + 4 * h2 + e] * inv) & 0xff)) << (8 * e);
+            w[h2] = pk; }
+        *(v2u*)(qrow + 512 * j + 8 * lane) = w; }
+    if (lane == 0) *sca = (1.0f / sqrtf(s * (1.0f / DM) + RMS_EPS)) * mx * (1.0f / 127.0f);
+}
+__device__ __forceinline__ void p0_absmax_item(const float* W, const float* gain, int N, unsigned* cmax, int item, int lane) {
+    const int nblk = N / 256, kb = item / nblk, nb = item % nblk, k0 = 64 * kb, n0 = 256 * nb + 4 * lane;
+    f32x4 m = (f32x4){0.f, 0.f, 0.f, 0.f};
+#pragma unroll 8
+    for (int i = 0; i < 64; ++i) { const f32x4 v = *(const f32x4*)(W + (size_t)(k0 + i) * N + n0); const float g = gain[k0 + i];
+        m.x = fmaxf(m.x, fabsf(v.x * g)); m.y = fmaxf(m.y, fabsf(v.y * g)); m.z = fmaxf(m.z, fabsf(v.z * g)); m.w = fmaxf(m.w, fabsf(v.w * g)); }
+    atomicMax(cmax + n0, __float_as_uint(m.x)); atomicMax(cmax + n0 + 1, __float_as_uint(m.y)); atomicMax(cmax + n0 + 2, __float_as_uint(m.z)); atomicMax(cmax + n0 + 3, __float_as_uint(m.w));
+}
+__device__ __forceinline__ void p0_quant_item(const float* W, const float* gain, int N, unsigned char* WQ, const unsigned* cmax, float* sw, int mode, LAS float* scr, int item, int lane) {
+    const int nblk = N / 32, kb = item / nblk, nb = item % nblk, k0 = 64 * kb, n0 = 32 * nb;
+#pragma unroll 8
+    for (int i = 0; i < 32; ++i) { const int kk = 2 * i + (lane >> 5), k = k0 + kk;
+        scr[kk * 33 + (lane & 31)] = W[(size_t)k * N + n0 + (lane & 31)] * gain[k]; }
+    LDS_WAIT(); asm volatile("" ::: "memory");
+    const int c = lane & 3, r0 = rowmap(mode, n0);
+#pragma unroll
+    for (int j = 0; j < 2; ++j) { const int n = (lane >> 2) + 16 * j; const LAS float* s = scr + (16 * c) * 33 + n;
+        const float cm = __uint_as_float(cmax[n0 + n]); const float inv = cm > 0.f ? 127.0f / cm : 0.f;
+        v4u o;
+#pragma unroll
+        for (int w4 = 0; w4 < 4; ++w4) { unsigned pk = 0u;
+#pragma unroll
+            for (int e = 0; e < 4; ++e) pk |= ((unsigned)((int)rintf(s[(4 * w4 + e) * 33] * inv) & 0xff)) << (8 * e);
+            o[w4] = pk; }
+        *(v4u*)(WQ + (size_t)(r0 + n) * DM + k0 + 16 * c) = o;
+        if (kb == 0 && c == 0) sw[r0 + n] = cm * (1.0f / 127.0f); }
+    LDS_WAIT(); asm volatile("" ::: "memory");
+}
 __device__ __forceinline__ void phase_prep(const Args& a, LAS unsigned char* lds, int G, int vcu) {
     const int tid = threadIdx.x, lane = tid & 63, wave = __builtin_amdgcn_readfirstlane(tid >> 6);
     LAS float* scr = (LAS float*)(lds + wave * 16384);
     const int gw = vcu * NWAVES + wave, NGW = G * NWAVES;
     unsigned char* ws = a.ws;
-    constexpr int I_FI = (DM / 64) * (2 * DFF / 32), I_FO = (DFF / 64) * (DM / 32), I_MI = (DM / 64) * (INC / 32), I_SQ = (DM / 64) * (DM / 32), I_KV = (DM / 64) * (2 * DM / 32);
-    constexpr int NITEMS = 2 * I_FI + 2 * I_FO + I_MI + 3 * I_SQ + I_KV;
+    { constexpr int I_AM = (DM / 64) * (2 * DFF / 256); unsigned* cm = (unsigned*)(ws + WS_CMAX);
+      for (int it = gw; it < 2 * I_AM; it += NGW) { if (it < I_AM) p0_absmax_item(a.w_ffn1_in, a.g_ffn1, 2 * DFF, cm, it, lane); else p0_absmax_item(a.w_ffn2_in, a.g_ffn2, 2 * DFF, cm + 2 * DFF, it - I_AM, lane); } }
+    constexpr int I_FO = (DFF / 64) * (DM / 32), I_MI = (DM / 64) * (INC / 32), I_SQ = (DM / 64) * (DM / 32), I_KV = (DM / 64) * (2 * DM / 32);
+    constexpr int NITEMS = 2 * I_FO + I_MI + 3 * I_SQ + I_KV;
     for (int it = gw; it < NITEMS; it += NGW) {
         int r = it;
-        if (r < I_FI) { p0_transpose_item(a.w_ffn1_in, a.g_ffn1, nullptr, DM, 2 * DFF, (bf16_t*)(ws + WS_W1I), 1, scr, r, lane); continue; } r -= I_FI;
-        if (r < I_FI) { p0_transpose_item(a.w_ffn2_in, a.g_ffn2, nullptr, DM, 2 * DFF, (bf16_t*)(ws + WS_W2I), 1, scr, r, lane); continue; } r -= I_FI;
         if (r < I_FO) { p0_transpose_item(a.w_ffn1_out, nullptr, nullptr, DFF, DM, (bf16_t*)(ws + WS_W1O), 0, scr, r, lane); continue; } r -= I_FO;
         if (r < I_FO) { p0_transpose_item(a.w_ffn2_out, nullptr, nullptr, DFF, DM, (bf16_t*)(ws + WS_W2O), 0, scr, r, lane); continue; } r -= I_FO;
         if (r < I_MI) { p0_transpose_item(a.w_mix_in, a.g_mix, nullptr, DM, INC, (bf16_t*)(ws + WS_WMI), 2, scr, r, lane); continue; } r -= I_MI;
@@ -393,7 +496,7 @@
         p0_transpose_item(a.w_xkv, a.g_mem, nullptr, DM, 2 * DM, (bf16_t*)(ws + WS_WXKV), 0, scr, r, lane);
     }
     for (int m = gw; m < T + MROWS; m += NGW) {
-        if (m < T) stats_row(a.x + (size_t)m * DM, (bf16_t*)(ws + WS_HB) + (size_t)m * DM, (float*)(ws + ws_ss(0)) + (size_t)m * 16, lane);
+        if (m < T) quant_row_f32(a.x + (size_t)m * DM, ws + WS_AQ + (size_t)m * DM, (float*)(ws + WS_SCA) + m, lane);
         else { const int r = m - T; stats_row(a.mem + (size_t)r * DM, (bf16_t*)(ws + WS_MEMB) + (size_t)r * DM, (float*)(ws + WS_SSMEM) + (size_t)r * 16, lane); }
     }
     float* rope = (float*)(ws + WS_ROPE);
@@ -405,6 +508,20 @@
         const float yf = (float)y;
         *(float2*)(rope + (size_t)i * 2) = make_float2(cosf(yf), sinf(yf));
     }
+}
+__device__ __forceinline__ void phase_prep_b(const Args& a, LAS unsigned char* lds, int G, int vcu) {
+    const int tid = threadIdx.x, lane = tid & 63, wave = __builtin_amdgcn_readfirstlane(tid >> 6);
+    LAS float* scr = (LAS float*)(lds + wave * 16384);
+    const int gw = vcu * NWAVES + wave, NGW = G * NWAVES; unsigned char* ws = a.ws;
+    constexpr int I_FI = (DM / 64) * (2 * DFF / 32); const unsigned* cm = (const unsigned*)(ws + WS_CMAX); float* sw = (float*)(ws + WS_SW);
+    for (int it = gw; it < 2 * I_FI; it += NGW) {
+        if (it < I_FI) p0_quant_item(a.w_ffn1_in, a.g_ffn1, 2 * DFF, ws + WS_W1I, cm, sw, 1, scr, it, lane);
+        else p0_quant_item(a.w_ffn2_in, a.g_ffn2, 2 * DFF, ws + WS_W2I, cm + 2 * DFF, sw + 2 * DFF, 1, scr, it - I_FI, lane);
+    }
+}
+__device__ __forceinline__ void phase_quant(const Args& a, int G, int vcu) {
+    const int tid = threadIdx.x, lane = tid & 63, wave = tid >> 6; unsigned char* ws = a.ws;
+    for (int m = vcu * NWAVES + wave; m < T; m += G * NWAVES) quant_row_bf16((const bf16_t*)(ws + WS_HB) + (size_t)m * DM, ws + WS_AQ + (size_t)m * DM, (float*)(ws + WS_SCA) + m, lane);
 }
 __device__ __forceinline__ int crow(int r, int hi) { return (r & 3) + 8 * (r >> 2) + 4 * hi; }
 __device__ __forceinline__ s16x4 vtr(const LAS unsigned char* p) { typedef short v4i16_t __attribute__((ext_vector_type(4))); return __builtin_bit_cast(s16x4, __builtin_amdgcn_ds_read_tr16_b64_v4i16((LAS v4i16_t*)p)); }
@@ -726,10 +843,10 @@
 }
 
 #define GEMM_PHASE(EPI, SCHED, g, S, E) pg8::gemm_phase<EPI, SCHED, true, true>(lds, g, S, E)
-__device__ __forceinline__ void ph_ffn_in(LAS unsigned char* lds, unsigned char* ws, int G, int bx, size_t wofs, int ssi) {
-    pg8::Gemm g{(const bf16_t*)(ws + WS_HB), (const bf16_t*)(ws + wofs), T, 2 * DFF, DM}; pg8::StaticOrder S; S.init(T, 2 * DFF, G, bx);
-    pg8::EpiSwiGLU E{(bf16_t*)(ws + WS_G), (const float*)(ws + ws_ss(ssi))};
-    GEMM_PHASE(pg8::EpiSwiGLU, pg8::StaticOrder, g, S, E);
+__device__ __forceinline__ void ph_ffn_in(LAS unsigned char* lds, unsigned char* ws, int G, int bx, size_t wofs, int which) {
+    pg8::Gemm g{(const bf16_t*)(ws + WS_AQ), (const bf16_t*)(ws + wofs), T, 2 * DFF, DM / 2}; pg8::StaticOrder S; S.init(T, 2 * DFF, G, bx);
+    pg8::EpiSwiGLU8 E{(bf16_t*)(ws + WS_G), (const float*)(ws + WS_SCA), (const float*)(ws + WS_SW) + which * 2 * DFF};
+    GEMM_PHASE(pg8::EpiSwiGLU8, pg8::StaticOrder, g, S, E);
 }
 template <bool F32IN> __device__ __forceinline__ void ph_resid(LAS unsigned char* lds, unsigned char* ws, int G, int bx, size_t aofs, size_t wofs, int K, const float* hin32, int sso, float w) {
     pg8::Gemm g{(const bf16_t*)(ws + aofs), (const bf16_t*)(ws + wofs), T, DM, K}; pg8::StaticOrder S; S.init(T, DM, G, bx);
@@ -754,7 +871,7 @@
     GEMM_PHASE(pg8::EpiScale, pg8::StaticOrder, g, S, E);
 }
 #ifndef PHMASK
-#define PHMASK 0xFFF
+#define PHMASK 0x3FFF
 #endif
 #ifndef REPEAT_PH
 #define REPEAT_PH -1
@@ -768,40 +885,44 @@
 #define IN(k) (((PHMASK >> (k)) & 1) && lo <= (k) && (k) < hi)
     volatile LAS unsigned* bst = (volatile LAS unsigned*)(lds + XTRA_OFF + 8192);
     if (threadIdx.x < 2) bst[threadIdx.x] = 0u;
-    if (bx == 0 && lo == 0) { unsigned* bw = (unsigned*)(ws + WS_CTL); for (int i = threadIdx.x; i < XCD_BAR_WORDS; i += NTHR) bw[i] = 0u; }
     __syncthreads();
-    XcdBarrier bar; bar.bar = (unsigned*)(ws + WS_CTL); bar.x = 0; bar.st = bst;
+    if (lo < 0) cg::this_grid().sync();
+    XcdBarrier bar = xcd_barrier_post((unsigned*)(ws + WS_CTL), bst);
 #define SEAM(k) do { if (IN(k) && IN((k) + 1)) xcd_barrier(bar); } while (0)
 #define RUN(k, CALL) do { if (IN(k)) { CALL; if (REPEAT_PH == (k)) { xcd_barrier(bar); CALL; } } } while (0)
 #ifdef EXTRA_SYNCS
     if (lo > 100) for (int i = 0; i < EXTRA_SYNCS; ++i) cg::this_grid().sync();
 #endif
-    if (IN(0)) phase_prep(a, lds, G, vcu);
-    if (IN(0) && IN(1)) { cg::this_grid().sync(); bar = xcd_barrier_post((unsigned*)(ws + WS_CTL), bst); }
+    RUN(0, phase_prep(a, lds, G, vcu));
+    SEAM(0);
 #ifdef EXTRA_SYNCS
     for (int i = 0; i < EXTRA_SYNCS; ++i) xcd_barrier(bar);
 #endif
-    RUN(1, ph_ffn_in(lds, ws, G, bx, WS_W1I, 0));
+    RUN(1, phase_prep_b(a, lds, G, vcu));
     SEAM(1);
-    RUN(2, ph_resid<true>(lds, ws, G, bx, WS_G, WS_W1O, DFF, a.x, 1, 0.5f));
+    RUN(2, ph_ffn_in(lds, ws, G, bx, WS_W1I, 0));
     SEAM(2);
-    RUN(3, ph_mix_in(lds, ws, G, bx));
+    RUN(3, ph_resid<true>(lds, ws, G, bx, WS_G, WS_W1O, DFF, a.x, 1, 0.5f));
     SEAM(3);
-    RUN(4, phase_swa(a, lds, G, vcu));
+    RUN(4, ph_mix_in(lds, ws, G, bx));
     SEAM(4);
-    RUN(5, ph_resid<false>(lds, ws, G, bx, WS_MIXED, WS_WMO, DM, nullptr, 2, 1.0f));
+    RUN(5, phase_swa(a, lds, G, vcu));
     SEAM(5);
-    RUN(6, ph_xq(lds, ws, G, bx));
+    RUN(6, ph_resid<false>(lds, ws, G, bx, WS_MIXED, WS_WMO, DM, nullptr, 2, 1.0f));
     SEAM(6);
-    RUN(7, phase_xattn(a, lds, G, vcu));
+    RUN(7, ph_xq(lds, ws, G, bx));
     SEAM(7);
-    RUN(8, ph_resid<false>(lds, ws, G, bx, WS_XO, WS_WXO, DM, nullptr, 3, 1.0f));
+    RUN(8, phase_xattn(a, lds, G, vcu));
     SEAM(8);
-    RUN(9, ph_ffn_in(lds, ws, G, bx, WS_W2I, 3));
+    RUN(9, ph_resid<false>(lds, ws, G, bx, WS_XO, WS_WXO, DM, nullptr, 3, 1.0f));
     SEAM(9);
-    RUN(10, ph_resid<false>(lds, ws, G, bx, WS_G, WS_W2O, DFF, nullptr, 4, 0.5f));
+    RUN(10, phase_quant(a, G, vcu));
     SEAM(10);
-    RUN(11, phase_final(a, G, vcu));
+    RUN(11, ph_ffn_in(lds, ws, G, bx, WS_W2I, 1));
+    SEAM(11);
+    RUN(12, ph_resid<false>(lds, ws, G, bx, WS_G, WS_W2O, DFF, nullptr, 4, 0.5f));
+    SEAM(12);
+    RUN(13, phase_final(a, G, vcu));
 #undef IN
 #undef SEAM
 #undef RUN
@@ -824,6 +945,7 @@
         grid = cus;
     }
     if (grid < 0) return;
+    if (hipMemsetAsync((char*)d_ws + WS_CTL, 0, 65536, stream) != hipSuccess) { fprintf(stderr, "kernel_launch: hipMemsetAsync failed\n"); return; }
     Args a{}; fill_args(a, d_in, d_out, d_ws); a.ph_lo = 0; a.ph_hi = NPH;
     void* args[] = {&a};
     const hipError_t e = hipLaunchCooperativeKernel((const void*)mk_fwd, dim3(grid), dim3(NTHR), args, LDS_BYTES, stream);
```
